# Kernel optimization log

Measured on AMD Instinct MI355X. Metric: run time of the kernel, lower is better.

## Reference

```python
"""One inference step of a hybrid decoder trunk (DEPTH layers, here 1) serving a prompt group and a sample group with shared weights.

Each layer: RMSNorm -> one combined input projection whose columns are partitioned among
  (A) native sparse attention (NSA): compressed-block, top-k selected-block (gathered) and sliding-window branches,
      each with its own K/V projection, combined by per-head sigmoid gates, T5 relative-position bias on all logits;
  (B) HGRN2 gated linear recurrence with state expansion (per-token exact, evaluated in chunks);
  each branch widened with a SiLU gate path, projected to D_MODEL, merged by per-channel sigmoid gates,
  one output projection, residual add. One final RMSNorm.

Inputs:
  x_prompt (BATCH, SEQ, D_MODEL), x_sample (DEC_BATCH, DEC_SEQ, D_MODEL)
  cache_cmp_k / cache_cmp_v / cache_sel_k / cache_sel_v : (DEPTH, N_POOL, PAGE_SIZE, NSA_KV, NSA_HD), paged full K/V rows
  state_win_k / state_win_v : (DEPTH, DEC_BATCH, WIN_BUF, NSA_KV, NSA_HD), WIN_BUF = min(WINDOW, PAST_LEN)
  state_hgrn : (DEPTH, DEC_BATCH, HG_HEADS, HG_DK, HG_DV)
  page_table : (DEC_BATCH, N_PAGES) int32, N_PAGES = PAST_LEN // PAGE_SIZE
Output tuple:
  (y_prompt (BATCH, SEQ, D_MODEL), y_sample (DEC_BATCH, DEC_SEQ, D_MODEL),
   p_cmp_k, p_cmp_v, p_sel_k, p_sel_v : (DEPTH, BATCH, SEQ, NSA_KV, NSA_HD) new K/V rows of the prompt,
   p_win_k, p_win_v : (DEPTH, BATCH, min(WINDOW, SEQ), NSA_KV, NSA_HD) window buffers left by the prompt,
   p_hgrn : (DEPTH, BATCH, HG_HEADS, HG_DK, HG_DV) final recurrent state of the prompt,
   s_cmp_k, s_cmp_v, s_sel_k, s_sel_v : (DEPTH, DEC_BATCH, DEC_SEQ, NSA_KV, NSA_HD) new K/V rows of the sample tokens,
   s_win_k, s_win_v : (DEPTH, DEC_BATCH, WIN_BUF, NSA_KV, NSA_HD) updated window buffers,
   s_hgrn : (DEPTH, DEC_BATCH, HG_HEADS, HG_DK, HG_DV) updated recurrent state)
"""
import math
import jax, jax.numpy as jnp
from jax import lax
import numpy as np

D_MODEL = 1024
BATCH = 8
SEQ = 2048
DEPTH = 1
DEC_BATCH = 128
DEC_SEQ = 4
PAST_LEN = 2048
PAGE_SIZE = 128

NSA_HEADS = 8
NSA_KV = 2
NSA_HD = 64
NSA_REP = NSA_HEADS // NSA_KV
CMP_LEN = 32
CMP_STRIDE = 16
CMP_HID = 64
SEL_BLOCK = 64
SEL_TOPN = 8
WINDOW = 512
Q_BLOCK = 128
HG_HEADS = 4
HG_DK = 128
HG_DV = 128
HG_CHUNK = 64
N_BUCKETS = 32
MAX_DIST = 128
EPS = 1e-6
NEG = -1e30
FORCED = 1e9

A_WIDTH = NSA_HEADS * NSA_HD
A_KV = NSA_KV * NSA_HD
B_WIDTH = HG_HEADS * HG_DV
B_KEY = HG_HEADS * HG_DK
SPLIT_SIZES = (A_WIDTH, 6 * A_KV, 3 * NSA_HEADS, A_WIDTH, B_KEY, B_KEY, B_WIDTH, B_WIDTH, D_MODEL, D_MODEL)
IN_COLS = sum(SPLIT_SIZES)


def rmsnorm(x, g):
    x32 = x.astype(jnp.float32)
    return x32 * lax.rsqrt(jnp.mean(x32 * x32, axis=-1, keepdims=True) + EPS) * g.astype(jnp.float32)


def t5_bucket(rel):
    n = jnp.maximum(rel, 0)
    exact = N_BUCKETS // 2
    nf = jnp.maximum(n, 1).astype(jnp.float32)
    large = exact + (jnp.log(nf / exact) / math.log(MAX_DIST / exact) * (N_BUCKETS - exact)).astype(jnp.int32)
    large = jnp.minimum(large, N_BUCKETS - 1)
    return jnp.where(n < exact, n, large)


def masked_softmax(s, mask):
    s = jnp.where(mask, s.astype(jnp.float32), NEG)
    p = jax.nn.softmax(s, axis=-1)
    return jnp.where(mask, p, 0.0)


def compress(kv, pos, w1, w2):
    B, L = kv.shape[:2]
    nc = (L - CMP_LEN) // CMP_STRIDE + 1
    idx = np.arange(nc)[:, None] * CMP_STRIDE + np.arange(CMP_LEN)[None, :]
    blk = kv[:, idx] + pos[:, None, :]
    blk = jnp.swapaxes(blk, 2, 3).reshape(B, nc, NSA_KV, CMP_LEN * NSA_HD)
    out = jax.nn.silu(blk @ w1) @ w2
    end = jnp.asarray(np.arange(nc) * CMP_STRIDE + CMP_LEN - 1, jnp.int32)
    return out, end


def cover_matrix(nc, nb):
    cs = np.arange(nc) * CMP_STRIDE
    ce = cs + CMP_LEN
    bs = np.arange(nb) * SEL_BLOCK
    be = bs + SEL_BLOCK
    ov = np.clip(np.minimum(ce[:, None], be[None, :]) - np.maximum(cs[:, None], bs[None, :]), 0, None) / CMP_STRIDE
    return jnp.asarray(ov, jnp.float32)


def nsa_context(kc, vc, ks, vs, pos_k, w1_k, w2_k, pos_v, w1_v, w2_v):
    B, L = kc.shape[:2]
    k_cmp, cend = compress(kc, pos_k, w1_k, w2_k)
    v_cmp, _ = compress(vc, pos_v, w1_v, w2_v)
    pad = (-L) % SEL_BLOCK
    nb = (L + pad) // SEL_BLOCK
    padw = ((0, 0), (0, pad), (0, 0), (0, 0))
    ks_blk = jnp.pad(ks, padw).reshape(B, nb, SEL_BLOCK, NSA_KV, NSA_HD)
    vs_blk = jnp.pad(vs, padw).reshape(B, nb, SEL_BLOCK, NSA_KV, NSA_HD)
    return (k_cmp, v_cmp, cend, cover_matrix(k_cmp.shape[1], nb), ks_blk, vs_blk)


def nsa_attend(q, gates, qpos, kc, vc, cmp_end, cover, ks_blk, vs_blk, kw, vw, kwpos, rel_bias):
    B, T = q.shape[:2]
    qg = q.reshape(B, T, NSA_KV, NSA_REP, NSA_HD).transpose(0, 2, 3, 1, 4) * (NSA_HD ** -0.5)
    table = rel_bias.T.reshape(NSA_KV, NSA_REP, N_BUCKETS)
    sc = jnp.einsum('bgrtd,bngd->bgrtn', qg, kc) + table[:, :, t5_bucket(qpos[:, None] - cmp_end[None, :])]
    pc = masked_softmax(sc, cmp_end[None, :] <= qpos[:, None])
    o_cmp = jnp.einsum('bgrtn,bngd->bgrtd', pc, vc)
    imp = jnp.einsum('bgrtn,nj->bgtj', pc, cover)
    nb = ks_blk.shape[1]
    j = jnp.arange(nb)[None, :]
    cur = (qpos // SEL_BLOCK)[:, None]
    valid = j * SEL_BLOCK <= qpos[:, None]
    forced = (j == 0) | (j == cur) | (j == cur - 1)
    score = jnp.where(valid, jnp.where(forced, FORCED, imp), -1.0)
    _, idx = lax.top_k(score, min(SEL_TOPN, nb))
    n_sel = idx.shape[-1]
    sel_ok = idx * SEL_BLOCK <= qpos[None, None, :, None]
    b_ix = jnp.arange(B)[:, None, None, None]
    g_ix = jnp.arange(NSA_KV)[None, :, None, None]
    ksg = ks_blk.transpose(0, 3, 1, 2, 4)[b_ix, g_ix, idx]
    vsg = vs_blk.transpose(0, 3, 1, 2, 4)[b_ix, g_ix, idx]
    kpos = idx[..., None] * SEL_BLOCK + jnp.arange(SEL_BLOCK)
    ms = (kpos <= qpos[None, None, :, None, None]) & sel_ok[..., None]
    bk = t5_bucket(qpos[None, None, :, None, None] - kpos)
    bias_s = table[jnp.arange(NSA_KV).reshape(1, NSA_KV, 1, 1, 1, 1),
                   jnp.arange(NSA_REP).reshape(1, 1, NSA_REP, 1, 1, 1), bk[:, :, None]]
    ss = jnp.einsum('bgrtd,bgtnsd->bgrtns', qg, ksg) + bias_s
    nk = n_sel * SEL_BLOCK
    ps = masked_softmax(ss.reshape(B, NSA_KV, NSA_REP, T, nk), ms.reshape(B, NSA_KV, 1, T, nk))
    o_sel = jnp.einsum('bgrtk,bgtkd->bgrtd', ps, vsg.reshape(B, NSA_KV, T, nk, NSA_HD))
    rel_w = qpos[:, None] - kwpos[None, :]
    mw = (rel_w >= 0) & (rel_w < WINDOW) & (kwpos[None, :] >= 0)
    sw = jnp.einsum('bgrtd,blgd->bgrtl', qg, kw) + table[:, :, t5_bucket(rel_w)]
    o_win = jnp.einsum('bgrtl,blgd->bgrtd', masked_softmax(sw, mw), vw)
    g = jax.nn.sigmoid(gates.astype(jnp.float32)).reshape(B, T, 3, NSA_KV, NSA_REP).transpose(2, 0, 3, 4, 1)[..., None]
    o = g[0] * o_cmp + g[1] * o_sel + g[2] * o_win
    return o.transpose(0, 3, 1, 2, 4).reshape(B, T, A_WIDTH)


def hgrn2_scan(q, k, v, g, S0):
    B, T, H, _ = q.shape
    C = math.gcd(T, HG_CHUNK)
    nC = T // C
    def to_chunks(a):
        return a.reshape(B, nC, C, H, a.shape[-1]).transpose(1, 0, 3, 2, 4)
    tri = jnp.tril(jnp.ones((C, C), bool))[:, :, None]
    def step(S, xs):
        qc, kc, vc, gc = xs
        G = jnp.cumsum(gc, axis=2)
        o_inter = jnp.einsum('bhtd,bhde->bhte', qc * jnp.exp(G), S)
        D = jnp.where(tri, G[:, :, :, None, :] - G[:, :, None, :, :], -jnp.inf)
        A = jnp.einsum('bhtd,bhtsd,bhsd->bhts', qc, jnp.exp(D), kc)
        o = o_inter + jnp.einsum('bhts,bhse->bhte', A, vc)
        Gl = G[:, :, -1, :]
        S = jnp.exp(Gl)[..., None] * S + jnp.einsum('bhsd,bhse->bhde', kc * jnp.exp(Gl[:, :, None, :] - G), vc)
        return S, o
    S, o = lax.scan(step, S0, (to_chunks(q), to_chunks(k), to_chunks(v), to_chunks(g)))
    return o.transpose(1, 0, 3, 2, 4).reshape(B, T, H, -1), S


def hgrn2_branch(qB, fB, iB, zB, S0, lb, norm_g):
    B, T, _ = qB.shape
    shp = (B, T, HG_HEADS, HG_DK)
    lbh = lb.reshape(HG_HEADS, HG_DK)
    f = lbh + (1.0 - lbh) * jax.nn.sigmoid(fB.astype(jnp.float32).reshape(shp))
    o, S = hgrn2_scan(qB.astype(jnp.float32).reshape(shp), 1.0 - f,
                      iB.astype(jnp.float32).reshape(B, T, HG_HEADS, HG_DV), jnp.log(f), S0)
    o = o * lax.rsqrt(jnp.mean(o * o, axis=-1, keepdims=True) + EPS)
    return o.reshape(B, T, B_WIDTH) * norm_g * jax.nn.silu(zB), S


def project_inputs(x, norm_g, w_in):
    offs = np.cumsum(SPLIT_SIZES)[:-1].tolist()
    return jnp.split(rmsnorm(x, norm_g) @ w_in, offs, axis=-1)


def merge_out(x, oA, oB, mA, mB, w_ba, w_bb, w_out):
    y = jax.nn.sigmoid(mA) * (oA @ w_ba) + jax.nn.sigmoid(mB) * (oB @ w_bb)
    return x + y @ w_out


def layer_prompt(x, norm_g, w_in, pos_k, w1_k, w2_k, pos_v, w1_v, w2_v, rel_bias, lb, hg_norm_g, w_ba, w_bb, w_out):
    B, T, _ = x.shape
    qA, kvA, gA, zA, qB, fB, iB, zB, mA, mB = project_inputs(x, norm_g, w_in)
    q = qA.reshape(B, T, NSA_HEADS, NSA_HD)
    kc, vc, ks, vs, kw, vw = [a.reshape(B, T, NSA_KV, NSA_HD) for a in jnp.split(kvA, 6, axis=-1)]
    ctx = nsa_context(kc, vc, ks, vs, pos_k, w1_k, w2_k, pos_v, w1_v, w2_v)
    padw = ((0, 0), (WINDOW, 0), (0, 0), (0, 0))
    kw_pad = jnp.pad(kw, padw)
    vw_pad = jnp.pad(vw, padw)
    nq = T // Q_BLOCK
    qb = jnp.swapaxes(q.reshape(B, nq, Q_BLOCK, NSA_HEADS, NSA_HD), 0, 1)
    gb = jnp.swapaxes(gA.reshape(B, nq, Q_BLOCK, 3 * NSA_HEADS), 0, 1)
    def one_block(args):
        q_i, g_i, b = args
        start = b * Q_BLOCK
        qpos = start + jnp.arange(Q_BLOCK)
        kwb = lax.dynamic_slice_in_dim(kw_pad, start, WINDOW + Q_BLOCK, axis=1)
        vwb = lax.dynamic_slice_in_dim(vw_pad, start, WINDOW + Q_BLOCK, axis=1)
        kwpos = start - WINDOW + jnp.arange(WINDOW + Q_BLOCK)
        return nsa_attend(q_i, g_i, qpos, *ctx, kwb, vwb, kwpos, rel_bias)
    oA = lax.map(one_block, (qb, gb, jnp.arange(nq)))
    oA = jnp.swapaxes(oA, 0, 1).reshape(B, T, A_WIDTH) * jax.nn.silu(zA)
    S0 = jnp.zeros((B, HG_HEADS, HG_DK, HG_DV), jnp.float32)
    oB, S = hgrn2_branch(qB, fB, iB, zB, S0, lb, hg_norm_g)
    h = merge_out(x, oA, oB, mA, mB, w_ba, w_bb, w_out)
    wb = min(WINDOW, T)
    return h, (kc, vc, ks, vs, kw[:, T - wb:], vw[:, T - wb:], S)


def layer_sample(x, ck, cv, sk, sv, wk, wv, S0, page_table, norm_g, w_in, pos_k, w1_k, w2_k, pos_v, w1_v, w2_v,
                 rel_bias, lb, hg_norm_g, w_ba, w_bb, w_out):
    B, T, _ = x.shape
    qA, kvA, gA, zA, qB, fB, iB, zB, mA, mB = project_inputs(x, norm_g, w_in)
    q = qA.reshape(B, T, NSA_HEADS, NSA_HD)
    kc, vc, ks, vs, kw, vw = [a.reshape(B, T, NSA_KV, NSA_HD) for a in jnp.split(kvA, 6, axis=-1)]
    def with_past(cache, new):
        past = cache[page_table].reshape(B, -1, NSA_KV, NSA_HD)
        return jnp.concatenate([past, new], axis=1)
    ctx = nsa_context(with_past(ck, kc), with_past(cv, vc), with_past(sk, ks), with_past(sv, vs),
                      pos_k, w1_k, w2_k, pos_v, w1_v, w2_v)
    wb = wk.shape[1]
    kw_all = jnp.concatenate([wk, kw], axis=1)
    vw_all = jnp.concatenate([wv, vw], axis=1)
    kwpos = PAST_LEN - wb + jnp.arange(wb + T)
    qpos = PAST_LEN + jnp.arange(T)
    oA = nsa_attend(q, gA, qpos, *ctx, kw_all, vw_all, kwpos, rel_bias) * jax.nn.silu(zA)
    oB, S = hgrn2_branch(qB, fB, iB, zB, S0.astype(jnp.float32), lb, hg_norm_g)
    h = merge_out(x, oA, oB, mA, mB, w_ba, w_bb, w_out)
    return h, (kc, vc, ks, vs, kw_all[:, T:], vw_all[:, T:], S)


def setup_inputs(seed: int = 0) -> dict:
    key = jax.random.key(seed)
    k = jax.random.split(key, 32)
    n_pages = PAST_LEN // PAGE_SIZE
    n_pool = (DEC_BATCH * n_pages * 5) // 4
    win_buf = min(WINDOW, PAST_LEN)
    def nrm(kk, shape, s):
        return jax.random.normal(kk, shape, jnp.float32) * s
    pshape = (DEPTH, n_pool, PAGE_SIZE, NSA_KV, NSA_HD)
    wshape = (DEPTH, DEC_BATCH, win_buf, NSA_KV, NSA_HD)
    page_table = jax.random.permutation(k[9], n_pool)[:DEC_BATCH * n_pages].reshape(DEC_BATCH, n_pages).astype(jnp.int32)
    return {
        'x_prompt': nrm(k[0], (BATCH, SEQ, D_MODEL), 1.0),
        'x_sample': nrm(k[1], (DEC_BATCH, DEC_SEQ, D_MODEL), 1.0),
        'cache_cmp_k': nrm(k[2], pshape, 1.0),
        'cache_cmp_v': nrm(k[3], pshape, 1.0),
        'cache_sel_k': nrm(k[4], pshape, 1.0),
        'cache_sel_v': nrm(k[5], pshape, 1.0),
        'state_win_k': nrm(k[6], wshape, 1.0),
        'state_win_v': nrm(k[7], wshape, 1.0),
        'state_hgrn': nrm(k[8], (DEPTH, DEC_BATCH, HG_HEADS, HG_DK, HG_DV), 1.0),
        'page_table': page_table,
        'norm_g': 1.0 + nrm(k[10], (DEPTH, D_MODEL), 0.02),
        'w_in': nrm(k[11], (DEPTH, D_MODEL, IN_COLS), D_MODEL ** -0.5),
        'cmp_pos_k': nrm(k[12], (DEPTH, CMP_LEN, NSA_HD), 0.5),
        'cmp_w1_k': nrm(k[13], (DEPTH, CMP_LEN * NSA_HD, CMP_HID), (CMP_LEN * NSA_HD) ** -0.5),
        'cmp_w2_k': nrm(k[14], (DEPTH, CMP_HID, NSA_HD), 1.5 * CMP_HID ** -0.5),
        'cmp_pos_v': nrm(k[15], (DEPTH, CMP_LEN, NSA_HD), 0.5),
        'cmp_w1_v': nrm(k[16], (DEPTH, CMP_LEN * NSA_HD, CMP_HID), (CMP_LEN * NSA_HD) ** -0.5),
        'cmp_w2_v': nrm(k[17], (DEPTH, CMP_HID, NSA_HD), 1.5 * CMP_HID ** -0.5),
        'rel_bias': nrm(k[18], (N_BUCKETS, NSA_HEADS), 0.5),
        'hg_lower': nrm(k[19], (DEPTH + 1, B_KEY), 1.0),
        'hg_norm_g': 1.0 + nrm(k[20], (DEPTH, B_WIDTH), 0.02),
        'w_branch_a': nrm(k[21], (DEPTH, A_WIDTH, D_MODEL), A_WIDTH ** -0.5),
        'w_branch_b': nrm(k[22], (DEPTH, B_WIDTH, D_MODEL), B_WIDTH ** -0.5),
        'w_out': nrm(k[23], (DEPTH, D_MODEL, D_MODEL), D_MODEL ** -0.5),
        'final_g': 1.0 + nrm(k[24], (D_MODEL,), 0.02),
    }


def reference(x_prompt, x_sample, cache_cmp_k, cache_cmp_v, cache_sel_k, cache_sel_v, state_win_k, state_win_v,
              state_hgrn, page_table, norm_g, w_in, cmp_pos_k, cmp_w1_k, cmp_w2_k, cmp_pos_v, cmp_w1_v, cmp_w2_v,
              rel_bias, hg_lower, hg_norm_g, w_branch_a, w_branch_b, w_out, final_g):
    lower = jnp.cumsum(jax.nn.softmax(hg_lower.astype(jnp.float32), axis=0), axis=0)
    hp, hs = x_prompt, x_sample
    p_list, s_list = [], []
    for l in range(DEPTH):
        hp, st_p = layer_prompt(hp, norm_g[l], w_in[l], cmp_pos_k[l], cmp_w1_k[l], cmp_w2_k[l], cmp_pos_v[l],
                                cmp_w1_v[l], cmp_w2_v[l], rel_bias, lower[l], hg_norm_g[l],
                                w_branch_a[l], w_branch_b[l], w_out[l])
        hs, st_s = layer_sample(hs, cache_cmp_k[l], cache_cmp_v[l], cache_sel_k[l], cache_sel_v[l],
                                state_win_k[l], state_win_v[l], state_hgrn[l], page_table,
                                norm_g[l], w_in[l], cmp_pos_k[l], cmp_w1_k[l], cmp_w2_k[l], cmp_pos_v[l],
                                cmp_w1_v[l], cmp_w2_v[l], rel_bias, lower[l], hg_norm_g[l],
                                w_branch_a[l], w_branch_b[l], w_out[l])
        p_list.append(st_p)
        s_list.append(st_s)
    p_cmp_k, p_cmp_v, p_sel_k, p_sel_v, p_win_k, p_win_v, p_hgrn = [jnp.stack(s, axis=0) for s in zip(*p_list)]
    s_cmp_k, s_cmp_v, s_sel_k, s_sel_v, s_win_k, s_win_v, s_hgrn = [jnp.stack(s, axis=0) for s in zip(*s_list)]
    y_prompt = rmsnorm(hp, final_g).astype(x_prompt.dtype)
    y_sample = rmsnorm(hs, final_g).astype(x_sample.dtype)
    return (y_prompt, y_sample, p_cmp_k, p_cmp_v, p_sel_k, p_sel_v, p_win_k, p_win_v, p_hgrn,
            s_cmp_k, s_cmp_v, s_sel_k, s_sel_v, s_win_k, s_win_v, s_hgrn)
```

## Files before the change

### kernel.hip

```cpp
#include <hip/hip_runtime.h>
#include <hip/hip_cooperative_groups.h>
#include <cstdio>
namespace cg = cooperative_groups;

#define DI __device__ __forceinline__
typedef unsigned short u16;
typedef __attribute__((ext_vector_type(8))) short bf16x8;
typedef __attribute__((ext_vector_type(4))) short s16x4;
typedef __attribute__((ext_vector_type(16))) float f32x16;
typedef __attribute__((ext_vector_type(4))) float f32x4;
typedef __attribute__((ext_vector_type(2))) float f32x2;
typedef __attribute__((ext_vector_type(2))) __bf16 bf16x2v;
#define MFMA32(a, b, c) __builtin_amdgcn_mfma_f32_32x32x16_bf16((a), (b), (c), 0, 0, 0)
#define MFMA16(a, b, c) __builtin_amdgcn_mfma_f32_16x16x32_bf16((a), (b), (c), 0, 0, 0)

constexpr int D_MODEL = 1024, BATCH = 8, SEQ = 2048, DEC_BATCH = 128, DEC_SEQ = 4, PAST = 2048;
constexpr int NTP = BATCH * SEQ;
constexpr int NTS = DEC_BATCH * DEC_SEQ;
constexpr int NT = NTP + NTS;
constexpr int IN_COLS = 5912, NPAD = 6016;
constexpr int NSEQ = BATCH + DEC_BATCH;

constexpr size_t O_YP = 0;
constexpr size_t O_YS = O_YP + (size_t)NTP * 1024;
constexpr size_t O_PCK = O_YS + (size_t)NTS * 1024;
constexpr size_t O_PWK = O_PCK + 4 * (size_t)NTP * 128;
constexpr size_t O_PHG = O_PWK + 2 * (size_t)BATCH * 512 * 128;
constexpr size_t O_SCK = O_PHG + (size_t)BATCH * 4 * 128 * 128;
constexpr size_t O_SWK = O_SCK + 4 * (size_t)NTS * 128;
constexpr size_t O_SHG = O_SWK + 2 * (size_t)DEC_BATCH * 512 * 128;
constexpr size_t O_END = O_SHG + (size_t)DEC_BATCH * 4 * 128 * 128;

constexpr size_t al256(size_t x) { return (x + 255) & ~(size_t)255; }
constexpr size_t W_WINT = 0;
constexpr size_t W_WBAT = al256(W_WINT + (size_t)NPAD * 1024 * 2);
constexpr size_t W_WBBT = al256(W_WBAT + (size_t)1024 * 512 * 2);
constexpr size_t W_WOUTT = al256(W_WBBT + (size_t)1024 * 512 * 2);
constexpr size_t W_W1T = al256(W_WOUTT + (size_t)1024 * 1024 * 2);
constexpr size_t W_C1 = al256(W_W1T + (size_t)2 * 128 * 1024 * 2);
constexpr size_t W_XN = al256(W_C1 + 2 * 64 * 4);
constexpr size_t W_Q = al256(W_XN + (size_t)NT * 1024 * 2);
constexpr size_t W_KV = al256(W_Q + (size_t)NT * 512 * 2);
constexpr size_t W_VST = al256(W_KV + (size_t)6 * NT * 128 * 2);
constexpr size_t W_VWT = al256(W_VST + (size_t)8 * 2 * 64 * 2048 * 2);
constexpr size_t W_GATE = al256(W_VWT + (size_t)8 * 2 * 64 * 2048 * 2);
constexpr size_t W_ZA = al256(W_GATE + (size_t)NT * 24 * 4);
constexpr size_t W_QB = al256(W_ZA + (size_t)NT * 512 * 2);
constexpr size_t W_KB = al256(W_QB + (size_t)NT * 512 * 2);
constexpr size_t W_GB = al256(W_KB + (size_t)NT * 512 * 2);
constexpr size_t W_VB = al256(W_GB + (size_t)NT * 512 * 4);
constexpr size_t W_ZB = al256(W_VB + (size_t)NT * 512 * 2);
constexpr size_t W_SA = al256(W_ZB + (size_t)NT * 512 * 2);
constexpr size_t W_SB = al256(W_SA + (size_t)NT * 1024 * 2);
constexpr size_t W_KCMP = al256(W_SB + (size_t)NT * 1024 * 2);
constexpr size_t W_VCMP = al256(W_KCMP + (size_t)NSEQ * 2 * 128 * 64 * 2);
constexpr size_t W_VCMPT = al256(W_VCMP + (size_t)NSEQ * 2 * 128 * 64 * 2);
constexpr size_t W_OA = al256(W_VCMPT + (size_t)8 * 2 * 64 * 128 * 2);
constexpr size_t W_OB = al256(W_OA + (size_t)NT * 512 * 2);
constexpr size_t W_Y = al256(W_OB + (size_t)NT * 512 * 2);
constexpr size_t W_SS = al256(W_Y + (size_t)NT * 1024 * 2);
constexpr size_t W_ORAW = al256(W_SS + (size_t)NT * 16 * 4);
constexpr size_t W_OSS = al256(W_ORAW + (size_t)NTP * 512 * 4);
constexpr size_t W_QG = al256(W_OSS + (size_t)NTP * 8 * 4);
constexpr size_t W_DST = al256(W_QG + (size_t)NTP * 512 * 2);
constexpr size_t W_DEC = al256(W_DST + (size_t)1024 * 128 * 128 * 4);
constexpr size_t W_SPT = al256(W_DEC + (size_t)1024 * 128 * 4);
constexpr size_t W_BAR = al256(W_SPT + (size_t)1024 * 128 * 128 * 2);
constexpr size_t W_END = al256(W_BAR + 3456 * 4);

struct Params {
  const float* x_prompt; const float* x_sample;
  const float* cck; const float* ccv; const float* csk; const float* csv;
  const float* swk; const float* swv; const float* shg; const int* pt;
  const float* norm_g; const float* w_in;
  const float* pos_k; const float* w1_k; const float* w2_k;
  const float* pos_v; const float* w1_v; const float* w2_v;
  const float* rel_bias; const float* hg_lower; const float* hg_norm_g;
  const float* w_ba; const float* w_bb; const float* w_out; const float* final_g;
  float* out; char* ws;
};

DI unsigned pk2(float a, float b) { f32x2 v = {a, b}; bf16x2v r = __builtin_convertvector(v, bf16x2v); return __builtin_bit_cast(unsigned, r); }
DI u16 f2bf(float a) { return (u16)(pk2(a, 0.f) & 0xffffu); }
DI float bf2f(u16 v) { return __uint_as_float(((unsigned)v) << 16); }
DI float bflo(unsigned v) { return __uint_as_float(v << 16); }
DI float bfhi(unsigned v) { return __uint_as_float(v & 0xffff0000u); }
DI float sigmoidf_(float x) { return 1.f / (1.f + __expf(-x)); }
DI float siluf_(float x) { return x / (1.f + __expf(-x)); }
DI int otid() { int t = threadIdx.x; asm volatile("" : "+v"(t)); return t; }
DI int crow(int reg, int h) { return (reg & 3) + 8 * (reg >> 2) + 4 * h; }
DI float wave_sum(float v) {
#pragma unroll
  for (int o = 32; o >= 1; o >>= 1) v += __shfl_xor(v, o);
  return v;
}
DI float wave_max(float v) {
#pragma unroll
  for (int o = 32; o >= 1; o >>= 1) v = fmaxf(v, __shfl_xor(v, o));
  return v;
}

__device__ const unsigned char T5B[128] = {
  0,1,2,3,4,5,6,7,8,9,10,11,12,13,14,15,
  16,16,16,17,17,18,18,18,19,19,19,20,20,20,20,21,
  21,21,21,22,22,22,22,22,23,23,23,23,23,23,24,24,
  24,24,24,24,25,25,25,25,25,25,25,26,26,26,26,26,
  26,26,26,27,27,27,27,27,27,27,27,27,27,28,28,28,
  28,28,28,28,28,28,28,29,29,29,29,29,29,29,29,29,
  29,29,29,30,30,30,30,30,30,30,30,30,30,30,30,30,
  30,31,31,31,31,31,31,31,31,31,31,31,31,31,31,31};

DI void transpose_tile(const float* __restrict__ src, int ldsrc, int K, int N, int k0, int n0,
                       u16* __restrict__ dst, int lddst, int dst_row_off, int dst_k0, int winperm, float* tl) {
  const int tid = threadIdx.x;
  __syncthreads();
  {
    const int n = tid & 63, kb = tid >> 6;
#pragma unroll
    for (int i = 0; i < 16; ++i) {
      const int kk = kb + 4 * i;
      float v = 0.f;
      if (n0 + n < N && k0 + kk < K) v = src[(size_t)(k0 + kk) * ldsrc + n0 + n];
      tl[kk * 65 + n] = v;
    }
  }
  __syncthreads();
  {
    const int k = (tid & 31) * 2, nb = tid >> 5;
#pragma unroll
    for (int i = 0; i < 8; ++i) {
      const int nn = nb + 8 * i;
      int n = n0 + nn;
      if (n < N) {
        if (winperm) n = (n < 1280) ? n : ((n < 1304) ? (5888 + n - 1280) : (n - 24));
        const unsigned v = pk2(tl[k * 65 + nn], tl[(k + 1) * 65 + nn]);
        *(unsigned*)(dst + (size_t)(dst_row_off + n) * lddst + dst_k0 + k) = v;
      }
    }
  }
}

constexpr int P0_WIN = 16 * 93;
constexpr int P0_WBA = 8 * 16, P0_WBB = 8 * 16, P0_WOUT = 16 * 16, P0_W1 = 32 * 2;
constexpr int P0_TR = P0_WIN + P0_WBA + P0_WBB + P0_WOUT + P0_W1;
constexpr int P0_C1 = 2;
constexpr int P0_NORM = NT / 4;
constexpr int P0_WCP = 2 * DEC_BATCH;
constexpr int P0_PAD = NPAD - IN_COLS;
constexpr int P0_TOTAL = P0_TR + P0_C1 + P0_NORM + P0_WCP + P0_PAD;

DI void phase0_item(const Params& p, int it, char* lds) {
  const int tid = threadIdx.x, lane = tid & 63, wave = tid >> 6;
  float* tl = (float*)lds;
  if (it < P0_TR) {
    if (it < P0_WIN) {
      const int kt = it / 93, nt = it % 93;
      transpose_tile(p.w_in, IN_COLS, 1024, IN_COLS, kt * 64, nt * 64, (u16*)(p.ws + W_WINT), 1024, 0, kt * 64, 1, tl);
      return;
    }
    it -= P0_WIN;
    if (it < P0_WBA) { const int kt = it / 16, nt = it % 16;
      transpose_tile(p.w_ba, 1024, 512, 1024, kt * 64, nt * 64, (u16*)(p.ws + W_WBAT), 512, 0, kt * 64, 0, tl); return; }
    it -= P0_WBA;
    if (it < P0_WBB) { const int kt = it / 16, nt = it % 16;
      transpose_tile(p.w_bb, 1024, 512, 1024, kt * 64, nt * 64, (u16*)(p.ws + W_WBBT), 512, 0, kt * 64, 0, tl); return; }
    it -= P0_WBB;
    if (it < P0_WOUT) { const int kt = it / 16, nt = it % 16;
      transpose_tile(p.w_out, 1024, 1024, 1024, kt * 64, nt * 64, (u16*)(p.ws + W_WOUTT), 1024, 0, kt * 64, 0, tl); return; }
    it -= P0_WOUT;
    { const int kv = it >> 5, kt = it & 31;
      const float* w1 = kv ? p.w1_v : p.w1_k;
      transpose_tile(w1, 64, 2048, 64, kt * 64, 0, (u16*)(p.ws + W_W1T) + (size_t)kv * 128 * 1024, 1024,
                     (kt >= 16) ? 64 : 0, (kt & 15) * 64, 0, tl); return; }
  }
  it -= P0_TR;
  if (it < P0_C1) {
    const float* pos = it ? p.pos_v : p.pos_k; const float* w1 = it ? p.w1_v : p.w1_k;
    const int j = tid & 63, part = tid >> 6;
    float s = 0.f;
    for (int i = part * 512; i < part * 512 + 512; ++i) s += pos[i] * w1[(size_t)i * 64 + j];
    __syncthreads();
    tl[part * 64 + j] = s;
    __syncthreads();
    if (tid < 64) ((float*)(p.ws + W_C1))[it * 64 + tid] = tl[tid] + tl[64 + tid] + tl[128 + tid] + tl[192 + tid];
    return;
  }
  it -= P0_C1;
  if (it < P0_NORM) {
    const int row = it * 4 + wave;
    const float* x = (row < NTP) ? (p.x_prompt + (size_t)row * 1024) : (p.x_sample + (size_t)(row - NTP) * 1024);
    float4 v[4]; float ss = 0.f;
#pragma unroll
    for (int i = 0; i < 4; ++i) { v[i] = *(const float4*)(x + (i * 64 + lane) * 4); ss += v[i].x * v[i].x + v[i].y * v[i].y + v[i].z * v[i].z + v[i].w * v[i].w; }
    ss = wave_sum(ss);
    const float rs = rsqrtf(ss * (1.f / 1024.f) + 1e-6f);
    u16* xn = (u16*)(p.ws + W_XN) + (size_t)row * 1024;
#pragma unroll
    for (int i = 0; i < 4; ++i) {
      const float4 g = *(const float4*)(p.norm_g + (i * 64 + lane) * 4);
      uint2 o; o.x = pk2(v[i].x * rs * g.x, v[i].y * rs * g.y); o.y = pk2(v[i].z * rs * g.z, v[i].w * rs * g.w);
      *(uint2*)(xn + (i * 64 + lane) * 4) = o;
    }
    return;
  }
  it -= P0_NORM;
  if (it < P0_WCP) {
    const int kv = it / DEC_BATCH, b = it % DEC_BATCH;
    const float4* src = (const float4*)((kv ? p.swv : p.swk) + ((size_t)b * 512 + 4) * 128);
    float4* dst = (float4*)(p.out + O_SWK + (size_t)kv * DEC_BATCH * 512 * 128 + (size_t)b * 512 * 128);
    for (int i = tid; i < 508 * 32; i += 256) dst[i] = src[i];
    return;
  }
  it -= P0_WCP;
  { u16* d = (u16*)(p.ws + W_WINT) + (size_t)(IN_COLS + it) * 1024; *(uint2*)(d + tid * 4) = make_uint2(0u, 0u); }
}

constexpr int GST = 72;
struct LoadBf16 {
  const u16* base; int ld;
  DI uint4 load(int row, int ch, int kt) const { return *(const uint4*)(base + (size_t)row * ld + kt * 64 + ch * 8); }
};
struct LoadCellBf16 {
  const u16* base;
  DI uint4 load(int row, int ch, int kt) const { return *(const uint4*)(base + (size_t)(row * 16 + kt) * 128 + ch * 8); }
};
struct LoadCellPage {
  const float* cache; const int* pt; int g;
  DI uint4 load(int row, int ch, int kt) const {
    const int pos = row * 16 + kt; const int page = pt[pos >> 7];
    const float* s = cache + (((size_t)page * 128 + (pos & 127)) * 2 + g) * 64 + ch * 8;
    const float4 a = *(const float4*)s, b = *(const float4*)(s + 4);
    uint4 r; r.x = pk2(a.x, a.y); r.y = pk2(a.z, a.w); r.z = pk2(b.x, b.y); r.w = pk2(b.z, b.w); return r;
  }
};

template <int NI, class AL, class BL>
DI void gemm_main(f32x16 (&acc)[2][NI], const AL& al, const BL& bl, int nkt, char* lds) {
  u16* sA = (u16*)lds; u16* sB = sA + 128 * GST;
  const int tid = otid(), lane = tid & 63, wave = tid >> 6, wm = wave >> 1, wn = wave & 1;
  const int lrow = tid >> 3, lch = tid & 7, r = lane & 31, h = lane >> 5;
  uint4 ra[4], rb[2 * NI];
#pragma unroll
  for (int i = 0; i < 4; ++i) ra[i] = al.load(lrow + 32 * i, lch, 0);
#pragma unroll
  for (int i = 0; i < 2 * NI; ++i) rb[i] = bl.load(lrow + 32 * i, lch, 0);
  for (int kt = 0; kt < nkt; ++kt) {
    __syncthreads();
#pragma unroll
    for (int i = 0; i < 4; ++i) *(uint4*)(sA + (lrow + 32 * i) * GST + lch * 8) = ra[i];
#pragma unroll
    for (int i = 0; i < 2 * NI; ++i) *(uint4*)(sB + (lrow + 32 * i) * GST + lch * 8) = rb[i];
    __syncthreads();
    if (kt + 1 < nkt) {
#pragma unroll
      for (int i = 0; i < 4; ++i) ra[i] = al.load(lrow + 32 * i, lch, kt + 1);
#pragma unroll
      for (int i = 0; i < 2 * NI; ++i) rb[i] = bl.load(lrow + 32 * i, lch, kt + 1);
    }
#pragma unroll
    for (int s = 0; s < 4; ++s) {
      bf16x8 a[2], bb[NI];
#pragma unroll
      for (int mi = 0; mi < 2; ++mi) a[mi] = *(const bf16x8*)(sA + (wm * 64 + mi * 32 + r) * GST + s * 16 + 8 * h);
#pragma unroll
      for (int ni = 0; ni < NI; ++ni) bb[ni] = *(const bf16x8*)(sB + (wn * 32 * NI + ni * 32 + r) * GST + s * 16 + 8 * h);
#pragma unroll
      for (int mi = 0; mi < 2; ++mi)
#pragma unroll
        for (int ni = 0; ni < NI; ++ni) acc[mi][ni] = MFMA32(a[mi], bb[ni], acc[mi][ni]);
    }
  }
}
template <int NI>
DI void zero_acc(f32x16 (&acc)[2][NI]) {
#pragma unroll
  for (int a = 0; a < 2; ++a)
#pragma unroll
    for (int b = 0; b < NI; ++b)
#pragma unroll
      for (int i = 0; i < 16; ++i) acc[a][b][i] = 0.f;
}

constexpr int G1_MT = NT / 128, G1_NT = NPAD / 128;
constexpr int P1_GEMM = G1_MT * G1_NT;
constexpr int P1_CMP = DEC_BATCH * 2 * 2;
constexpr int P1_TOTAL = P1_CMP + P1_GEMM;

DI void proj_tile(const Params& p, int tm, int tn, char* lds) {
  f32x16 acc[2][2]; zero_acc<2>(acc);
  LoadBf16 al{(const u16*)(p.ws + W_XN) + (size_t)tm * 128 * 1024, 1024};
  LoadBf16 bl{(const u16*)(p.ws + W_WINT) + (size_t)tn * 128 * 1024, 1024};
  gemm_main<2>(acc, al, bl, 16, lds);
  const int tid = otid(), lane = tid & 63, wave = tid >> 6, wm = wave >> 1, wn = wave & 1, r = lane & 31, h = lane >> 5;
  const bool samp = tm >= 128;
#pragma unroll
  for (int mi = 0; mi < 2; ++mi)
#pragma unroll
    for (int ni = 0; ni < 2; ++ni) {
      const int c = wn * 64 + ni * 32 + r;
      const int row0 = tm * 128 + wm * 64 + mi * 32;
      if (tn < 4) {
        u16* d = (u16*)(p.ws + W_Q) + tn * 128 + c;
#pragma unroll
        for (int i = 0; i < 16; ++i) d[(size_t)(row0 + crow(i, h)) * 512] = f2bf(acc[mi][ni][i] * 0.125f);
      } else if (tn < 10) {
        const int kvg = tn - 4;
        u16* d = (u16*)(p.ws + W_KV) + (size_t)kvg * NT * 128 + c;
#pragma unroll
        for (int i = 0; i < 16; ++i) {
          const int row = row0 + crow(i, h); const float v = acc[mi][ni][i];
          d[(size_t)row * 128] = f2bf(v);
          if (!samp) {
            if (kvg < 4) p.out[O_PCK + (size_t)kvg * NTP * 128 + (size_t)row * 128 + c] = v;
            else { const int t = row & 2047, b = row >> 11;
              if (t >= 1536) p.out[O_PWK + (size_t)(kvg - 4) * BATCH * 512 * 128 + ((size_t)b * 512 + t - 1536) * 128 + c] = v; }
          } else {
            const int srow = row - NTP;
            if (kvg < 4) p.out[O_SCK + (size_t)kvg * NTS * 128 + (size_t)srow * 128 + c] = v;
            else p.out[O_SWK + (size_t)(kvg - 4) * DEC_BATCH * 512 * 128 + ((size_t)(srow >> 2) * 512 + 508 + (srow & 3)) * 128 + c] = v;
          }
        }
        if (!samp && (kvg == 3 || kvg == 5)) {
          u16* vt = (u16*)(p.ws + (kvg == 3 ? W_VST : W_VWT));
          const int b = row0 >> 11, t0 = row0 & 2047, g = c >> 6, dd = c & 63;
          u16* drow = vt + ((size_t)(b * 2 + g) * 64 + dd) * 2048 + t0;
#pragma unroll
          for (int q = 0; q < 4; ++q) {
            uint2 o; o.x = pk2(acc[mi][ni][4 * q], acc[mi][ni][4 * q + 1]); o.y = pk2(acc[mi][ni][4 * q + 2], acc[mi][ni][4 * q + 3]);
            *(uint2*)(drow + 8 * q + 4 * h) = o;
          }
        }
      } else if (tn < 14 || (tn >= 26 && tn < 30)) {
        const bool isA = tn < 14; const int cc = (isA ? tn - 10 : tn - 26) * 128 + c;
        u16* d = (u16*)(p.ws + (isA ? W_ZA : W_ZB)) + cc;
#pragma unroll
        for (int i = 0; i < 16; ++i) d[(size_t)(row0 + crow(i, h)) * 512] = f2bf(siluf_(acc[mi][ni][i]));
      } else if (tn < 18 || (tn >= 22 && tn < 26)) {
        const bool isQ = tn < 18; const int cc = (isQ ? tn - 14 : tn - 22) * 128 + c;
        u16* d = (u16*)(p.ws + (isQ ? W_QB : W_VB)) + cc;
#pragma unroll
        for (int i = 0; i < 16; ++i) d[(size_t)(row0 + crow(i, h)) * 512] = f2bf(acc[mi][ni][i]);
      } else if (tn < 22) {
        const int cc = (tn - 18) * 128 + c;
        const float a0 = p.hg_lower[cc], a1 = p.hg_lower[512 + cc];
        const float lb = 1.f / (1.f + __expf(a1 - a0));
        u16* dk = (u16*)(p.ws + W_KB) + cc; float* dg = (float*)(p.ws + W_GB) + cc;
#pragma unroll
        for (int i = 0; i < 16; ++i) {
          const size_t row = row0 + crow(i, h);
          const float sg = sigmoidf_(acc[mi][ni][i]);
          const float f = lb + (1.f - lb) * sg;
          dg[row * 512] = __logf(f);
          dk[row * 512] = f2bf((1.f - lb) * (1.f - sg));
        }
      } else if (tn < 46) {
        const bool isA = tn < 38; const int cc = (isA ? tn - 30 : tn - 38) * 128 + c;
        u16* d = (u16*)(p.ws + (isA ? W_SA : W_SB)) + cc;
#pragma unroll
        for (int i = 0; i < 16; ++i) d[(size_t)(row0 + crow(i, h)) * 1024] = f2bf(sigmoidf_(acc[mi][ni][i]));
      } else {
        if (c < 24) {
          float* d = (float*)(p.ws + W_GATE) + c;
#pragma unroll
          for (int i = 0; i < 16; ++i) d[(size_t)(row0 + crow(i, h)) * 24] = sigmoidf_(acc[mi][ni][i]);
        }
      }
    }
}

template <class AL>
DI void comp_tile(const Params& p, const AL& al, int seq, int g, int kv, char* lds) {
  f32x16 acc[2][2]; zero_acc<2>(acc);
  LoadBf16 bl{(const u16*)(p.ws + W_W1T) + (size_t)kv * 128 * 1024, 1024};
  gemm_main<2>(acc, al, bl, 16, lds);
  const int tid = otid(), lane = tid & 63, wave = tid >> 6, wm = wave >> 1, wn = wave & 1, r = lane & 31, h = lane >> 5;
  float* T = (float*)lds;
  float* w2s = T + 128 * 65;
  const float* c1 = (const float*)(p.ws + W_C1) + kv * 64;
  const float* w2 = kv ? p.w2_v : p.w2_k;
  __syncthreads();
  for (int i = tid; i < 4096; i += 256) w2s[i] = w2[i];
  if (wn == 1) {
#pragma unroll
    for (int mi = 0; mi < 2; ++mi)
#pragma unroll
      for (int ni = 0; ni < 2; ++ni)
#pragma unroll
        for (int i = 0; i < 16; ++i) T[(wm * 64 + mi * 32 + crow(i, h)) * 65 + ni * 32 + r] = acc[mi][ni][i];
  }
  __syncthreads();
  if (wn == 0) {
#pragma unroll
    for (int mi = 0; mi < 2; ++mi)
#pragma unroll
      for (int ni = 0; ni < 2; ++ni)
#pragma unroll
        for (int i = 0; i < 16; ++i) {
          const int n = wm * 64 + mi * 32 + crow(i, h), j = ni * 32 + r;
          float hv = 0.f;
          if (n < 127) hv = siluf_(acc[mi][ni][i] + T[(n + 1) * 65 + j] + c1[j]);
          acc[mi][ni][i] = hv;
        }
  }
  __syncthreads();
  if (wn == 0) {
#pragma unroll
    for (int mi = 0; mi < 2; ++mi)
#pragma unroll
      for (int ni = 0; ni < 2; ++ni)
#pragma unroll
        for (int i = 0; i < 16; ++i) T[(wm * 64 + mi * 32 + crow(i, h)) * 65 + ni * 32 + r] = acc[mi][ni][i];
  }
  __syncthreads();
  {
    const int n = tid >> 1, eh = tid & 1;
    float o[32];
#pragma unroll
    for (int e = 0; e < 32; ++e) o[e] = 0.f;
#pragma unroll 2
    for (int j = 0; j < 64; ++j) {
      const float hv = T[n * 65 + j];
#pragma unroll
      for (int e = 0; e < 32; ++e) o[e] += hv * w2s[j * 64 + eh * 32 + e];
    }
    u16* dst = (u16*)(p.ws + (kv ? W_VCMP : W_KCMP)) + ((size_t)(seq * 2 + g) * 128 + n) * 64 + eh * 32;
#pragma unroll
    for (int e = 0; e < 32; e += 2) *(unsigned*)(dst + e) = pk2(o[e], o[e + 1]);
    if (kv == 1 && seq < BATCH) {
      u16* dt = (u16*)(p.ws + W_VCMPT) + ((size_t)(seq * 2 + g) * 64 + eh * 32) * 128 + n;
#pragma unroll
      for (int e = 0; e < 32; ++e) dt[(size_t)e * 128] = f2bf(o[e]);
    }
  }
  __syncthreads();
}

DI void phase1_item(const Params& p, int it, char* lds) {
  if (it < P1_CMP) {
    const int kv = it & 1, g = (it >> 1) & 1, b = it >> 2;
    LoadCellPage al{kv ? p.ccv : p.cck, p.pt + b * 16, g};
    comp_tile(p, al, BATCH + b, g, kv, lds);
    return;
  }
  it -= P1_CMP;
  const int tm = it / G1_NT, tn = it % G1_NT;
  proj_tile(p, tm, tn, lds);
}


DI void hgrn_sample_item(const Params& p, int it, char* lds) {
  const int b = it >> 2, h = it & 3, tid = otid(), lane = tid & 63, wave = tid >> 6;
  float* sf = (float*)lds; float* sk = sf + 512; float* sq = sk + 512; float* sv = sq + 512; float* so = sv + 512;
  __syncthreads();
  for (int i = tid; i < 512; i += 256) {
    const int t = i >> 7, c = i & 127; const size_t off = (size_t)(NTP + b * 4 + t) * 512 + h * 128 + c;
    sf[i] = __expf(((const float*)(p.ws + W_GB))[off]);
    sk[i] = bf2f(((const u16*)(p.ws + W_KB))[off]);
    sq[i] = bf2f(((const u16*)(p.ws + W_QB))[off]);
    sv[i] = bf2f(((const u16*)(p.ws + W_VB))[off]);
  }
  __syncthreads();
  const int e = tid & 127, dh = tid >> 7;
  const float* S0 = p.shg + (size_t)(b * 4 + h) * 128 * 128;
  float* S1 = p.out + O_SHG + (size_t)(b * 4 + h) * 128 * 128;
  const float v0 = sv[e], v1 = sv[128 + e], v2 = sv[256 + e], v3 = sv[384 + e];
  float o0 = 0.f, o1 = 0.f, o2 = 0.f, o3 = 0.f;
#pragma unroll 4
  for (int d = dh * 64; d < dh * 64 + 64; ++d) {
    float st = S0[(size_t)d * 128 + e];
    st = sf[d] * st + sk[d] * v0;             o0 += sq[d] * st;
    st = sf[128 + d] * st + sk[128 + d] * v1; o1 += sq[128 + d] * st;
    st = sf[256 + d] * st + sk[256 + d] * v2; o2 += sq[256 + d] * st;
    st = sf[384 + d] * st + sk[384 + d] * v3; o3 += sq[384 + d] * st;
    S1[(size_t)d * 128 + e] = st;
  }
  so[(dh * 4 + 0) * 128 + e] = o0; so[(dh * 4 + 1) * 128 + e] = o1; so[(dh * 4 + 2) * 128 + e] = o2; so[(dh * 4 + 3) * 128 + e] = o3;
  __syncthreads();
  {
    const int t = wave; const size_t row = (size_t)(NTP + b * 4 + t);
    const float a0 = so[t * 128 + lane] + so[(4 + t) * 128 + lane];
    const float a1 = so[t * 128 + 64 + lane] + so[(4 + t) * 128 + 64 + lane];
    const float ss = wave_sum(a0 * a0 + a1 * a1);
    const float rs = rsqrtf(ss * (1.f / 128.f) + 1e-6f);
    const u16* zb = (const u16*)(p.ws + W_ZB) + row * 512 + h * 128; u16* ob = (u16*)(p.ws + W_OB) + row * 512 + h * 128;
    ob[lane] = f2bf(a0 * rs * p.hg_norm_g[h * 128 + lane] * bf2f(zb[lane]));
    ob[64 + lane] = f2bf(a1 * rs * p.hg_norm_g[h * 128 + 64 + lane] * bf2f(zb[64 + lane]));
  }
}

typedef __attribute__((address_space(3))) s16x4 lds_s16x4;
DI s16x4 tr_read(const u16* ptr) { return __builtin_amdgcn_ds_read_tr16_b64_v4i16((lds_s16x4*)ptr); }
DI bf16x8 cat8(s16x4 lo, s16x4 hi) { return __builtin_shufflevector(lo, hi, 0, 1, 2, 3, 4, 5, 6, 7); }
constexpr int HST = 136;

DI void hgrn_h1_item(const Params& p, int it, char* lds) {
  const int c = it & 31, h = (it >> 5) & 3, b = it >> 7;
  const int tid = otid(), lane = tid & 63, w = __builtin_amdgcn_readfirstlane(tid >> 6), half = tid >> 7;
  const int c16 = lane & 15, hq = lane >> 4, tq = c16 >> 2, tp = c16 & 3;
  const int d = tid & 127, col = h * 128 + d;
  u16* Qe = (u16*)lds; u16* Ke = Qe + 64 * HST; u16* Vv = Ke + 64 * HST; u16* Am = Vv + 64 * HST;
  float* Rr = (float*)(Am + 64 * 72); float* G63 = Rr + 128;
  const u16* qB = (const u16*)(p.ws + W_QB); const u16* kB = (const u16*)(p.ws + W_KB); const u16* vB = (const u16*)(p.ws + W_VB);
  const float* gB = (const float*)(p.ws + W_GB);
  const size_t tok0 = (size_t)b * 2048 + c * 64;
  __syncthreads();
  float G[32];
  {
    float run = 0.f;
#pragma unroll
    for (int i = 0; i < 32; ++i) { run += gB[(tok0 + half * 32 + i) * 512 + col]; G[i] = run; }
    if (half == 0) Rr[d] = run;
  }
#pragma unroll
  for (int i = 0; i < 4; ++i) {
    const int idx = tid + 256 * i, s_ = idx >> 4, cc = idx & 15;
    *(uint4*)(Vv + s_ * HST + cc * 8) = *(const uint4*)(vB + (tok0 + s_) * 512 + h * 128 + cc * 8);
  }
  __syncthreads();
  {
    const float R = Rr[d];
    const float base = half ? R : 0.f;
    u16* qg = (u16*)(p.ws + W_QG);
#pragma unroll
    for (int i = 0; i < 32; ++i) {
      const int t = half * 32 + i;
      const float gt = base + G[i];
      const float q = bf2f(qB[(tok0 + t) * 512 + col]), k = bf2f(kB[(tok0 + t) * 512 + col]);
      const float dq = fminf(fmaxf(gt - R, -80.f), 80.f);
      Qe[t * HST + d] = f2bf(q * __expf(dq));
      Ke[t * HST + d] = f2bf(k * __expf(-dq));
      qg[(tok0 + t) * 512 + col] = f2bf(q * __expf(gt));
    }
    if (half == 1) G63[d] = base + G[31];
  }
  __syncthreads();
  for (int j = 0; j <= w; ++j) {
    f32x4 x = f32x4{0.f, 0.f, 0.f, 0.f};
#pragma unroll
    for (int ks = 0; ks < 4; ++ks) {
      const bf16x8 a = *(const bf16x8*)(Qe + (16 * w + c16) * HST + ks * 32 + 8 * hq);
      const bf16x8 bb = *(const bf16x8*)(Ke + (16 * j + c16) * HST + ks * 32 + 8 * hq);
      x = MFMA16(a, bb, x);
    }
#pragma unroll
    for (int r = 0; r < 4; ++r) {
      const bool ok = (j < w) || (c16 <= 4 * hq + r);
      Am[(16 * w + 4 * hq + r) * 72 + 16 * j + c16] = f2bf(ok ? x[r] : 0.f);
    }
  }
  if ((w & 1) == 0) {
#pragma unroll
    for (int r = 0; r < 4; ++r) Am[(16 * w + 4 * hq + r) * 72 + 16 * (w + 1) + c16] = 0;
  }
  __syncthreads();
  bf16x8 vf[2][2];
#pragma unroll
  for (int ks = 0; ks < 2; ++ks)
#pragma unroll
    for (int et = 0; et < 2; ++et) {
      const u16* base = Vv + (32 * ks + 8 * hq + tq) * HST + 32 * w + 16 * et + 4 * tp;
      vf[ks][et] = cat8(tr_read(base), tr_read(base + 4 * HST));
    }
  {
    f32x4 o[4][2];
#pragma unroll
    for (int tt = 0; tt < 4; ++tt)
#pragma unroll
      for (int et = 0; et < 2; ++et) o[tt][et] = f32x4{0.f, 0.f, 0.f, 0.f};
#pragma unroll
    for (int tt = 0; tt < 4; ++tt)
#pragma unroll
      for (int ks = 0; ks <= (tt >> 1); ++ks) {
        const bf16x8 a = *(const bf16x8*)(Am + (16 * tt + c16) * 72 + 32 * ks + 8 * hq);
#pragma unroll
        for (int et = 0; et < 2; ++et) o[tt][et] = MFMA16(a, vf[ks][et], o[tt][et]);
      }
    float* oraw = (float*)(p.ws + W_ORAW);
#pragma unroll
    for (int tt = 0; tt < 4; ++tt)
#pragma unroll
      for (int et = 0; et < 2; ++et)
#pragma unroll
        for (int r = 0; r < 4; ++r) oraw[(tok0 + 16 * tt + 4 * hq + r) * 512 + h * 128 + 32 * w + 16 * et + c16] = o[tt][et][r];
  }
  float* dst = (float*)(p.ws + W_DST) + (size_t)it * 128 * 128;
#pragma unroll
  for (int dt = 0; dt < 8; ++dt) {
    bf16x8 kt[2];
#pragma unroll
    for (int ks = 0; ks < 2; ++ks) {
      const u16* base = Ke + (32 * ks + 8 * hq + tq) * HST + 16 * dt + 4 * tp;
      kt[ks] = cat8(tr_read(base), tr_read(base + 4 * HST));
    }
    f32x4 sc2;
#pragma unroll
    for (int r = 0; r < 4; ++r) sc2[r] = __expf(G63[16 * dt + 4 * hq + r] - Rr[16 * dt + 4 * hq + r]);
#pragma unroll
    for (int et = 0; et < 2; ++et) {
      f32x4 dd = f32x4{0.f, 0.f, 0.f, 0.f};
      dd = MFMA16(kt[0], vf[0][et], dd); dd = MFMA16(kt[1], vf[1][et], dd);
      *(float4*)(dst + (size_t)(32 * w + 16 * et + c16) * 128 + 16 * dt + 4 * hq) = make_float4(dd[0] * sc2[0], dd[1] * sc2[1], dd[2] * sc2[2], dd[3] * sc2[3]);
    }
  }
  if (tid < 128) ((float*)(p.ws + W_DEC))[(size_t)it * 128 + tid] = __expf(G63[tid]);
}

constexpr int H2_ITEMS = 8 * 4 * 128 * 32 / 256;
DI void hgrn_h2_item(const Params& p, int it) {
  const int gt = it * 256 + threadIdx.x, bh = gt >> 12, e = (gt >> 5) & 127, dq = gt & 31;
  const float* dst = (const float*)(p.ws + W_DST); const float* dec = (const float*)(p.ws + W_DEC); u16* spt = (u16*)(p.ws + W_SPT);
  float4 s = make_float4(0.f, 0.f, 0.f, 0.f);
#pragma unroll 4
  for (int c = 0; c < 32; ++c) {
    const size_t idx = ((size_t)(bh * 32 + c) * 128 + e) * 128 + dq * 4;
    const float4 d4 = *(const float4*)(dst + idx);
    const float4 k4 = *(const float4*)(dec + (size_t)(bh * 32 + c) * 128 + dq * 4);
    *(uint2*)(spt + idx) = make_uint2(pk2(s.x, s.y), pk2(s.z, s.w));
    s.x = k4.x * s.x + d4.x; s.y = k4.y * s.y + d4.y; s.z = k4.z * s.z + d4.z; s.w = k4.w * s.w + d4.w;
  }
  float* So = p.out + O_PHG + (size_t)bh * 128 * 128;
  So[(size_t)(dq * 4 + 0) * 128 + e] = s.x; So[(size_t)(dq * 4 + 1) * 128 + e] = s.y;
  So[(size_t)(dq * 4 + 2) * 128 + e] = s.z; So[(size_t)(dq * 4 + 3) * 128 + e] = s.w;
}

DI void hgrn_h3_item(const Params& p, int it) {
  const int c = it & 31, h = (it >> 5) & 3, b = it >> 7;
  const int tid = otid(), lane = tid & 63, w = tid >> 6, c16 = lane & 15, hq = lane >> 4;
  const size_t tok0 = (size_t)b * 2048 + c * 64 + 16 * w;
  const u16* qg = (const u16*)(p.ws + W_QG) + (tok0 + c16) * 512 + h * 128 + 8 * hq;
  bf16x8 af[4];
#pragma unroll
  for (int ks = 0; ks < 4; ++ks) af[ks] = *(const bf16x8*)(qg + 32 * ks);
  const float* oraw = (const float*)(p.ws + W_ORAW) + (tok0 + 4 * hq) * 512 + h * 128 + c16;
  const u16* spt = (const u16*)(p.ws + W_SPT) + ((size_t)it * 128 + c16) * 128 + 8 * hq;
  f32x4 acc[8];
#pragma unroll
  for (int et = 0; et < 8; ++et) {
#pragma unroll
    for (int r = 0; r < 4; ++r) acc[et][r] = oraw[(size_t)r * 512 + 16 * et];
#pragma unroll
    for (int ks = 0; ks < 4; ++ks) {
      const bf16x8 bfr = *(const bf16x8*)(spt + (size_t)(16 * et) * 128 + 32 * ks);
      acc[et] = MFMA16(af[ks], bfr, acc[et]);
    }
  }
  const u16* zb = (const u16*)(p.ws + W_ZB) + (tok0 + 4 * hq) * 512 + h * 128 + c16;
  u16* ob = (u16*)(p.ws + W_OB) + (tok0 + 4 * hq) * 512 + h * 128 + c16;
#pragma unroll
  for (int r = 0; r < 4; ++r) {
    float v = 0.f;
#pragma unroll
    for (int et = 0; et < 8; ++et) v += acc[et][r] * acc[et][r];
    v += __shfl_xor(v, 1); v += __shfl_xor(v, 2); v += __shfl_xor(v, 4); v += __shfl_xor(v, 8);
    const float rs = rsqrtf(v * (1.f / 128.f) + 1e-6f);
#pragma unroll
    for (int et = 0; et < 8; ++et)
      ob[(size_t)r * 512 + 16 * et] = f2bf(acc[et][r] * rs * p.hg_norm_g[h * 128 + 16 * et + c16] * bf2f(zb[(size_t)r * 512 + 16 * et]));
  }
}

template <int NR>
DI void sa_scores(const float* qrows_, const float4 (&kk)[16], float (&sc)[NR]) {
  const float* qrows = qrows_; asm volatile("" : "+v"(qrows));
#pragma unroll
  for (int r = 0; r < NR; ++r) {
    float a0 = 0.f, a1 = 0.f;
#pragma unroll
    for (int dq = 0; dq < 16; dq += 2) {
      const float4 q0 = *(const float4*)(qrows + r * 64 + dq * 4), q1 = *(const float4*)(qrows + r * 64 + dq * 4 + 4);
      a0 += q0.x * kk[dq].x + q0.y * kk[dq].y + q0.z * kk[dq].z + q0.w * kk[dq].w;
      a1 += q1.x * kk[dq + 1].x + q1.y * kk[dq + 1].y + q1.z * kk[dq + 1].z + q1.w * kk[dq + 1].w;
    }
    sc[r] = a0 + a1;
    asm volatile("" : "+v"(sc[r]) :: "memory");
  }
}
DI void sa_load_f32(const float* rowp, bool ok, float4 (&kk)[16]) {
#pragma unroll
  for (int i = 0; i < 16; ++i) kk[i] = ok ? ((const float4*)rowp)[i] : make_float4(0.f, 0.f, 0.f, 0.f);
}
template <int NR>
DI void sa_softmax(float* P, int nk, int row, int sub) {
  float m = -3.0e38f;
  for (int k = sub; k < nk; k += 16) m = fmaxf(m, P[k * NR + row]);
  m = fmaxf(m, __shfl_xor(m, 1)); m = fmaxf(m, __shfl_xor(m, 2)); m = fmaxf(m, __shfl_xor(m, 4)); m = fmaxf(m, __shfl_xor(m, 8));
  float l = 0.f;
  for (int k = sub; k < nk; k += 16) { const float sv = P[k * NR + row]; const float pv = (sv > -1.0e38f) ? __expf(sv - m) : 0.f; P[k * NR + row] = pv; l += pv; }
  l += __shfl_xor(l, 1); l += __shfl_xor(l, 2); l += __shfl_xor(l, 4); l += __shfl_xor(l, 8);
  const float inv = (l > 0.f) ? 1.f / l : 0.f;
  for (int k = sub; k < nk; k += 16) P[k * NR + row] *= inv;
}

DI void sample_attn_item(const Params& p, int it, char* lds) {
  const int b = it >> 1, g = it & 1, tid = otid(), lane = tid & 63, w = __builtin_amdgcn_readfirstlane(tid >> 6);
  float* qs = (float*)lds;
  float* Sc = qs + 1024;
  float* obuf = Sc + 9216;
  float* ofin = obuf + 4096;
  float* imp = ofin + 1024;
  int* sel = (int*)(imp + 4 * 33);
  float* btab = (float*)(sel + 32);
  __syncthreads();
  for (int i = tid; i < 1024; i += 256) { const int row = i >> 6, dd = i & 63, t = row >> 2, r = row & 3;
    qs[i] = bf2f(((const u16*)(p.ws + W_Q))[(size_t)(NTP + b * 4 + t) * 512 + (g * 4 + r) * 64 + dd]); }
  for (int i = tid; i < 4 * 129; i += 256) { const int r = i / 129, rel = i % 129; const int bk = rel < 128 ? T5B[rel] : 31; btab[i] = p.rel_bias[bk * 8 + g * 4 + r]; }
  __syncthreads();
  const int seq = BATCH + b;
  const float* gate = (const float*)(p.ws + W_GATE) + (size_t)(NTP + b * 4) * 24;
  const int srow = tid >> 4, ssub = tid & 15;
  if (w < 2) {
    const int n = 64 * w + lane; const bool okn = n < 127;
    float4 kk[16];
    const uint4* kp = (const uint4*)((const u16*)(p.ws + W_KCMP) + ((size_t)(seq * 2 + g) * 128 + n) * 64);
#pragma unroll
    for (int i = 0; i < 8; ++i) { const uint4 u = kp[i]; kk[2 * i] = make_float4(bflo(u.x), bfhi(u.x), bflo(u.y), bfhi(u.y)); kk[2 * i + 1] = make_float4(bflo(u.z), bfhi(u.z), bflo(u.w), bfhi(u.w)); }
    float sc[16]; sa_scores<16>(qs, kk, sc);
#pragma unroll
    for (int r = 0; r < 16; ++r) { const int rel = PAST + (r >> 2) - (16 * n + 31); sc[r] = okn ? sc[r] + btab[(r & 3) * 129 + (rel < 128 ? rel : 128)] : -3.0e38f; }
#pragma unroll
    for (int r4 = 0; r4 < 4; ++r4) *(float4*)(Sc + n * 16 + 4 * r4) = make_float4(sc[4 * r4], sc[4 * r4 + 1], sc[4 * r4 + 2], sc[4 * r4 + 3]);
  }
  __syncthreads();
  sa_softmax<16>(Sc, 128, srow, ssub);
  __syncthreads();
  {
    float o[16];
#pragma unroll
    for (int r = 0; r < 16; ++r) o[r] = 0.f;
    const u16* vc = (const u16*)(p.ws + W_VCMP) + (size_t)(seq * 2 + g) * 128 * 64 + lane;
    const int n1 = (32 * w + 32 < 127) ? 32 * w + 32 : 127;
#pragma unroll 8
    for (int n = 32 * w; n < n1; ++n) {
      const float v = bf2f(vc[(size_t)n * 64]);
#pragma unroll
      for (int r4 = 0; r4 < 4; ++r4) { const float4 p4 = *(const float4*)(Sc + n * 16 + 4 * r4); o[4 * r4] += p4.x * v; o[4 * r4 + 1] += p4.y * v; o[4 * r4 + 2] += p4.z * v; o[4 * r4 + 3] += p4.w * v; }
    }
#pragma unroll
    for (int r = 0; r < 16; ++r) obuf[(w * 16 + r) * 64 + lane] = o[r];
  }
  if (tid < 4 * 33) {
    const int t = tid / 33, j = tid % 33; float sm = 0.f;
    for (int u = -1; u <= 3; ++u) { const int n = 4 * j + u; if (n >= 0 && n < 127) { const float4 p4 = *(const float4*)(Sc + n * 16 + 4 * t); sm += (p4.x + p4.y + p4.z + p4.w) * ((u == -1 || u == 3) ? 1.f : 2.f); } }
    imp[tid] = sm;
  }
  __syncthreads();
  for (int i = tid; i < 1024; i += 256) { const int row = i >> 6; ofin[i] = gate[(row >> 2) * 24 + g * 4 + (row & 3)] * (obuf[i] + obuf[1024 + i] + obuf[2048 + i] + obuf[3072 + i]); }
  if (tid < 4) {
    const int t = tid; int* sl = sel + t * 8; sl[0] = 0; sl[1] = 31; sl[2] = 32;
    unsigned taken = 0u;
    for (int c = 0; c < 5; ++c) {
      float best = -1.f; int bi = 1;
      for (int j = 1; j <= 30; ++j) { const float v = imp[t * 33 + j]; if (!((taken >> j) & 1u) && v > best) { best = v; bi = j; } }
      taken |= 1u << bi; sl[3 + c] = bi;
    }
  }
  __syncthreads();
  {
    float* P = Sc + w * 2048;
    const int t = w; const int* sl = sel + t * 8;
    const float* fresh_k = p.out + O_SCK + 2 * (size_t)NTS * 128 + (size_t)(b * 4) * 128 + g * 64;
    const float* fresh_v = p.out + O_SCK + 3 * (size_t)NTS * 128 + (size_t)(b * 4) * 128 + g * 64;
    for (int jj = 0; jj < 8; ++jj) {
      const int blk = sl[jj];
      const float* kbase; bool okk;
      if (blk < 32) { const int page = p.pt[b * 16 + (blk >> 1)]; kbase = p.csk + (((size_t)page * 128 + (blk & 1) * 64) * 2 + g) * 64; okk = true; }
      else { kbase = fresh_k; okk = lane < 4; }
      float4 kk[16]; sa_load_f32(kbase + (size_t)(okk ? lane : 0) * 128, okk, kk);
      float sc[4]; sa_scores<4>(qs + 4 * t * 64, kk, sc);
      const int rel = PAST + t - (blk * 64 + lane);
      const bool ok = okk && rel >= 0;
      const int bi = rel < 0 ? 0 : (rel < 128 ? rel : 128);
      *(float4*)(P + (jj * 64 + lane) * 4) = make_float4(ok ? sc[0] + btab[bi] : -3.0e38f, ok ? sc[1] + btab[129 + bi] : -3.0e38f,
                                                        ok ? sc[2] + btab[258 + bi] : -3.0e38f, ok ? sc[3] + btab[387 + bi] : -3.0e38f);
    }
    __syncthreads();
    sa_softmax<4>(P, 512, lane >> 4, lane & 15);
    __syncthreads();
    float o[4] = {0.f, 0.f, 0.f, 0.f};
    for (int jj = 0; jj < 8; ++jj) {
      const int blk = sl[jj];
      const float* vbase; int ns;
      if (blk < 32) { const int page = p.pt[b * 16 + (blk >> 1)]; vbase = p.csv + (((size_t)page * 128 + (blk & 1) * 64) * 2 + g) * 64; ns = 64; }
      else { vbase = fresh_v; ns = 4; }
#pragma unroll 8
      for (int s_ = 0; s_ < ns; ++s_) {
        const float v = vbase[(size_t)s_ * 128 + lane];
        const float4 p4 = *(const float4*)(P + (jj * 64 + s_) * 4);
        o[0] += p4.x * v; o[1] += p4.y * v; o[2] += p4.z * v; o[3] += p4.w * v;
      }
    }
#pragma unroll
    for (int r = 0; r < 4; ++r) ofin[(4 * t + r) * 64 + lane] += gate[t * 24 + 8 + g * 4 + r] * o[r];
  }
  __syncthreads();
  {
    const float* fresh_k = p.out + O_SWK + ((size_t)b * 512 + 508) * 128 + g * 64;
    const float* fresh_v = p.out + O_SWK + (size_t)DEC_BATCH * 512 * 128 + ((size_t)b * 512 + 508) * 128 + g * 64;
    for (int j = w; j < 9; j += 4) {
      const int key = j * 64 + lane; const bool okk = key < 516;
      const float* rowp = (key < 512) ? (p.swk + ((size_t)b * 512 + key) * 128 + g * 64) : (fresh_k + (size_t)(okk ? key - 512 : 0) * 128);
      float4 kk[16]; sa_load_f32(rowp, okk, kk);
      float sc[16]; sa_scores<16>(qs, kk, sc);
#pragma unroll
      for (int r = 0; r < 16; ++r) {
        const int rel = PAST + (r >> 2) - (PAST - 512 + key);
        const bool ok = okk && rel >= 0 && rel < 512;
        sc[r] = ok ? sc[r] + btab[(r & 3) * 129 + (rel < 128 ? rel : 128)] : -3.0e38f;
      }
#pragma unroll
      for (int r4 = 0; r4 < 4; ++r4) *(float4*)(Sc + key * 16 + 4 * r4) = make_float4(sc[4 * r4], sc[4 * r4 + 1], sc[4 * r4 + 2], sc[4 * r4 + 3]);
    }
    __syncthreads();
    sa_softmax<16>(Sc, 576, srow, ssub);
    __syncthreads();
    float o[16];
#pragma unroll
    for (int r = 0; r < 16; ++r) o[r] = 0.f;
    const float* vst = p.swv + (size_t)b * 512 * 128 + g * 64 + lane;
#pragma unroll 4
    for (int key = 129 * w; key < 129 * w + 129; ++key) {
      const float v = (key < 512) ? vst[(size_t)key * 128] : fresh_v[(size_t)(key - 512) * 128 + lane];
#pragma unroll
      for (int r4 = 0; r4 < 4; ++r4) { const float4 p4 = *(const float4*)(Sc + key * 16 + 4 * r4); o[4 * r4] += p4.x * v; o[4 * r4 + 1] += p4.y * v; o[4 * r4 + 2] += p4.z * v; o[4 * r4 + 3] += p4.w * v; }
    }
#pragma unroll
    for (int r = 0; r < 16; ++r) obuf[(w * 16 + r) * 64 + lane] = o[r];
  }
  __syncthreads();
  for (int i = tid; i < 1024; i += 256) {
    const int row = i >> 6, dd = i & 63, t = row >> 2, r = row & 3, hd = g * 4 + r; const size_t tok = (size_t)(NTP + b * 4 + t);
    const float o = ofin[i] + gate[t * 24 + 16 + hd] * (obuf[i] + obuf[1024 + i] + obuf[2048 + i] + obuf[3072 + i]);
    ((u16*)(p.ws + W_OA))[tok * 512 + hd * 64 + dd] = f2bf(o * bf2f(((const u16*)(p.ws + W_ZA))[tok * 512 + hd * 64 + dd]));
  }
  __syncthreads();
}

constexpr int P2_HP = BATCH * 4 * 32;
constexpr int P2_CMP = BATCH * 2 * 2;
constexpr int P2_SA = DEC_BATCH * 2;
constexpr int P2_HS = DEC_BATCH * 4;
constexpr int P2_TOTAL = P2_HP + P2_CMP + P2_SA + P2_HS;
DI void phase2_item(const Params& p, int it, char* lds) {
  if (it < P2_SA) { sample_attn_item(p, it, lds); return; }
  it -= P2_SA;
  if (it < P2_CMP) {
    const int kv = it & 1, g = (it >> 1) & 1, b = it >> 2;
    LoadCellBf16 al{(const u16*)(p.ws + W_KV) + (size_t)kv * NT * 128 + (size_t)b * 2048 * 128 + g * 64};
    comp_tile(p, al, b, g, kv, lds); return;
  }
  it -= P2_CMP;
  if (it < P2_HP) { hgrn_h1_item(p, it, lds); return; }
  it -= P2_HP;
  hgrn_sample_item(p, it, lds);
}

constexpr int AKS = 72, AVS = 68, ACS = 132;
DI bf16x8 pack8(const f32x16& x, int s2) {
  uint4 u; u.x = pk2(x[8 * s2], x[8 * s2 + 1]); u.y = pk2(x[8 * s2 + 2], x[8 * s2 + 3]);
  u.z = pk2(x[8 * s2 + 4], x[8 * s2 + 5]); u.w = pk2(x[8 * s2 + 6], x[8 * s2 + 7]);
  return __builtin_bit_cast(bf16x8, u);
}
DI void zero16(f32x16& x) {
#pragma unroll
  for (int i = 0; i < 16; ++i) x[i] = 0.f;
}

template <bool WIN>
DI void attn_tile(const u16* Kt, const u16* Vt, const float* brel_r, const bf16x8 (&qf)[4], int qpos, int kpos0, bool lane_on,
                  float& m_run, float& l_run, f32x16 (&oacc)[2], int ql, int hh) {
  f32x16 sacc[2];
#pragma unroll
  for (int kt = 0; kt < 2; ++kt) {
    zero16(sacc[kt]);
#pragma unroll
    for (int ks = 0; ks < 4; ++ks) {
      const bf16x8 kf = *(const bf16x8*)(Kt + (32 * kt + ql) * AKS + 16 * ks + 8 * hh);
      sacc[kt] = MFMA32(kf, qf[ks], sacc[kt]);
    }
  }
  float mt = -1.0e30f;
#pragma unroll
  for (int kt = 0; kt < 2; ++kt)
#pragma unroll
    for (int i = 0; i < 16; ++i) {
      const int rel = qpos - (kpos0 + 32 * kt + crow(i, hh));
      const bool ok = lane_on && rel >= 0 && (!WIN || rel < 512);
      const float sv = sacc[kt][i] + brel_r[rel < 0 ? 0 : (rel < 128 ? rel : 128)];
      sacc[kt][i] = ok ? sv : -1.0e30f;
      mt = fmaxf(mt, sacc[kt][i]);
    }
  mt = fmaxf(mt, __shfl_xor(mt, 32));
  const float mn = fmaxf(m_run, mt);
  const float alpha = __expf(m_run - mn);
  m_run = mn;
  float ls = 0.f;
#pragma unroll
  for (int kt = 0; kt < 2; ++kt)
#pragma unroll
    for (int i = 0; i < 16; ++i) {
      const float pv = (sacc[kt][i] > -1.0e29f) ? __expf(sacc[kt][i] - mn) : 0.f;
      sacc[kt][i] = pv; ls += pv;
    }
  l_run = l_run * alpha + ls;
#pragma unroll
  for (int dt = 0; dt < 2; ++dt)
#pragma unroll
    for (int i = 0; i < 16; ++i) oacc[dt][i] *= alpha;
#pragma unroll
  for (int kt = 0; kt < 2; ++kt)
#pragma unroll
    for (int s2 = 0; s2 < 2; ++s2) {
      const bf16x8 pf = pack8(sacc[kt], s2);
#pragma unroll
      for (int dt = 0; dt < 2; ++dt) {
        const u16* vp = Vt + (32 * dt + ql) * AVS + 32 * kt + 16 * s2 + 4 * hh;
        const bf16x8 vf = cat8(*(const s16x4*)vp, *(const s16x4*)(vp + 8));
        oacc[dt] = MFMA32(vf, pf, oacc[dt]);
      }
    }
}

DI void attn_load_tile(u16* Kt, u16* Vt, const u16* ksrc  , const u16* vtsrc  ) {
  const int tid = otid();
#pragma unroll
  for (int i = 0; i < 2; ++i) {
    const int idx = tid + 256 * i, rw = idx >> 3, ch = idx & 7;
    *(uint4*)(Kt + rw * AKS + ch * 8) = *(const uint4*)(ksrc + (size_t)rw * 128 + ch * 8);
    const uint4 v = *(const uint4*)(vtsrc + (size_t)rw * 2048 + ch * 8);
    *(uint2*)(Vt + rw * AVS + ch * 8) = make_uint2(v.x, v.y);
    *(uint2*)(Vt + rw * AVS + ch * 8 + 4) = make_uint2(v.z, v.w);
  }
}

DI void prompt_attn_item(const Params& p, int it, char* lds) {
  const int qt = (it < 512) ? (63 - (it & 63)) : (it & 63), g = (it >> 6) & 1, b = (it >> 7) & 7;
  const int t0 = qt * 32;
  const int tid = otid(), lane = tid & 63, w = tid >> 6, ql = lane & 31, hh = lane >> 5, tl = ql >> 2, r = ql & 3;
  const int qpos = t0 + 8 * w + tl, head = g * 4 + r;
  const size_t tok = (size_t)b * 2048 + qpos;
  u16* Kt = (u16*)lds;
  u16* Vt = Kt + 128 * AKS;
  float* brel = (float*)(Vt + 64 * ACS);
  unsigned* wmask = (unsigned*)(brel + 4 * 129);
  const u16* Qb = (const u16*)(p.ws + W_Q);
  __syncthreads();
  for (int i = tid; i < 4 * 129; i += 256) { const int rr = i / 129, rel = i % 129; const int bk = rel < 128 ? T5B[rel] : 31; brel[i] = p.rel_bias[bk * 8 + g * 4 + rr]; }
  bf16x8 qf[4];
#pragma unroll
  for (int ks = 0; ks < 4; ++ks) qf[ks] = *(const bf16x8*)(Qb + tok * 512 + head * 64 + 16 * ks + 8 * hh);
  const float* gt = (const float*)(p.ws + W_GATE) + tok * 24;
  const float* brel_r = brel + r * 129;
  f32x16 of[2];
  unsigned selm;
  {
#pragma unroll
    for (int i = 0; i < 4; ++i) {
      const int idx = tid + 256 * i;
      { const int n = idx >> 3, ch = idx & 7;
        *(uint4*)(Kt + n * AKS + ch * 8) = *(const uint4*)((const u16*)(p.ws + W_KCMP) + ((size_t)(b * 2 + g) * 128 + n) * 64 + ch * 8); }
      { const int dd = idx >> 4, ch = idx & 15;
        const uint4 v = *(const uint4*)((const u16*)(p.ws + W_VCMPT) + ((size_t)(b * 2 + g) * 64 + dd) * 128 + ch * 8);
        *(uint2*)(Vt + dd * ACS + ch * 8) = make_uint2(v.x, v.y); *(uint2*)(Vt + dd * ACS + ch * 8 + 4) = make_uint2(v.z, v.w); }
    }
    __syncthreads();
    f32x16 sacc[4];
#pragma unroll
    for (int kt = 0; kt < 4; ++kt) {
      zero16(sacc[kt]);
#pragma unroll
      for (int ks = 0; ks < 4; ++ks) {
        const bf16x8 kf = *(const bf16x8*)(Kt + (32 * kt + ql) * AKS + 16 * ks + 8 * hh);
        sacc[kt] = MFMA32(kf, qf[ks], sacc[kt]);
      }
    }
    float mt = -1.0e30f;
#pragma unroll
    for (int kt = 0; kt < 4; ++kt)
#pragma unroll
      for (int i = 0; i < 16; ++i) {
        const int n = 32 * kt + crow(i, hh);
        const int rel = qpos - (16 * n + 31);
        const bool ok = rel >= 0 && n < 127;
        const float sv = sacc[kt][i] + brel_r[rel < 0 ? 0 : (rel < 128 ? rel : 128)];
        sacc[kt][i] = ok ? sv : -1.0e30f;
        mt = fmaxf(mt, sacc[kt][i]);
      }
    mt = fmaxf(mt, __shfl_xor(mt, 32));
    float ls = 0.f;
#pragma unroll
    for (int kt = 0; kt < 4; ++kt)
#pragma unroll
      for (int i = 0; i < 16; ++i) { const float pv = (sacc[kt][i] > -1.0e29f) ? __expf(sacc[kt][i] - mt) : 0.f; sacc[kt][i] = pv; ls += pv; }
    ls += __shfl_xor(ls, 32);
    const float inv = ls > 0.f ? 1.f / ls : 0.f;
#pragma unroll
    for (int kt = 0; kt < 4; ++kt)
#pragma unroll
      for (int i = 0; i < 16; ++i) sacc[kt][i] *= inv;
    f32x16 oc[2]; zero16(oc[0]); zero16(oc[1]);
#pragma unroll
    for (int kt = 0; kt < 4; ++kt)
#pragma unroll
      for (int s2 = 0; s2 < 2; ++s2) {
        const bf16x8 pf = pack8(sacc[kt], s2);
#pragma unroll
        for (int dt = 0; dt < 2; ++dt) {
          const u16* vp = Vt + (32 * dt + ql) * ACS + 32 * kt + 16 * s2 + 4 * hh;
          const bf16x8 vf = cat8(*(const s16x4*)vp, *(const s16x4*)(vp + 8));
          oc[dt] = MFMA32(vf, pf, oc[dt]);
        }
      }
    const float g0 = gt[head];
#pragma unroll
    for (int dt = 0; dt < 2; ++dt)
#pragma unroll
      for (int i = 0; i < 16; ++i) of[dt][i] = g0 * oc[dt][i];
    float im[16], cm[16];
#pragma unroll
    for (int kt = 0; kt < 4; ++kt)
#pragma unroll
      for (int q4 = 0; q4 < 4; ++q4) {
        const float p0 = sacc[kt][4 * q4], p1 = sacc[kt][4 * q4 + 1], p2 = sacc[kt][4 * q4 + 2], p3 = sacc[kt][4 * q4 + 3];
        im[4 * kt + q4] = 2.f * (p0 + p1 + p2) + p3; cm[4 * kt + q4] = p3;
      }
#pragma unroll
    for (int m = 0; m < 16; ++m) cm[m] = __shfl_xor(cm[m], 32);
#pragma unroll
    for (int m = 15; m >= 0; --m) im[m] += hh ? cm[m] : (m > 0 ? cm[m - 1] : 0.f);
#pragma unroll
    for (int m = 0; m < 16; ++m) { im[m] += __shfl_xor(im[m], 1); im[m] += __shfl_xor(im[m], 2); }
    float ev[16], od[16];
#pragma unroll
    for (int m = 0; m < 16; ++m) { const float ot = __shfl_xor(im[m], 32); ev[m] = hh ? ot : im[m]; od[m] = hh ? im[m] : ot; }
    const int cur = qpos >> 6;
    if (cur < 8) selm = (2u << cur) - 1u;
    else {
      selm = 1u | (1u << cur) | (1u << (cur - 1));
      for (int c = 0; c < 5; ++c) {
        float best = -1.f;
#pragma unroll
        for (int J = 0; J < 32; ++J) { const float v = (J <= cur && !((selm >> J) & 1u)) ? ((J & 1) ? od[J >> 1] : ev[J >> 1]) : -1.f; best = fmaxf(best, v); }
        int bi = 32;
#pragma unroll
        for (int J = 31; J >= 0; --J) { const float v = (J <= cur && !((selm >> J) & 1u)) ? ((J & 1) ? od[J >> 1] : ev[J >> 1]) : -1.f; if (v == best) bi = J; }
        if (best >= 0.f) selm |= 1u << bi;
      }
    }
    unsigned um = selm;
    um |= __shfl_xor(um, 4); um |= __shfl_xor(um, 8); um |= __shfl_xor(um, 16);
    if (lane == 0) wmask[w] = um;
  }
  __syncthreads();
  const unsigned un = wmask[0] | wmask[1] | wmask[2] | wmask[3];
  {
    float m_run = -1.0e30f, l_run = 0.f; f32x16 oacc[2]; zero16(oacc[0]); zero16(oacc[1]);
    const u16* ks = (const u16*)(p.ws + W_KV) + (size_t)2 * NT * 128 + (size_t)b * 2048 * 128 + g * 64;
    const u16* vt = (const u16*)(p.ws + W_VST) + (size_t)(b * 2 + g) * 64 * 2048;
    for (int j = 0; j < 32; ++j) {
      if (!((un >> j) & 1u)) continue;
      __syncthreads();
      attn_load_tile(Kt, Vt, ks + (size_t)j * 64 * 128, vt + j * 64);
      __syncthreads();
      const bool on = (selm >> j) & 1u;
      if (__ballot(on) != 0ull) attn_tile<false>(Kt, Vt, brel_r, qf, qpos, j * 64, on, m_run, l_run, oacc, ql, hh);
    }
    l_run += __shfl_xor(l_run, 32);
    const float sc = gt[8 + head] * (l_run > 0.f ? 1.f / l_run : 0.f);
#pragma unroll
    for (int dt = 0; dt < 2; ++dt)
#pragma unroll
      for (int i = 0; i < 16; ++i) of[dt][i] += sc * oacc[dt][i];
  }
  {
    float m_run = -1.0e30f, l_run = 0.f; f32x16 oacc[2]; zero16(oacc[0]); zero16(oacc[1]);
    const u16* kw = (const u16*)(p.ws + W_KV) + (size_t)4 * NT * 128 + (size_t)b * 2048 * 128 + g * 64;
    const u16* vt = (const u16*)(p.ws + W_VWT) + (size_t)(b * 2 + g) * 64 * 2048;
    const int jlo = (t0 >= 511) ? ((t0 - 511) >> 6) : 0, jhi = (t0 + 31) >> 6;
    for (int j = jlo; j <= jhi; ++j) {
      __syncthreads();
      attn_load_tile(Kt, Vt, kw + (size_t)j * 64 * 128, vt + j * 64);
      __syncthreads();
      attn_tile<true>(Kt, Vt, brel_r, qf, qpos, j * 64, true, m_run, l_run, oacc, ql, hh);
    }
    l_run += __shfl_xor(l_run, 32);
    const float sc = gt[16 + head] * (l_run > 0.f ? 1.f / l_run : 0.f);
#pragma unroll
    for (int dt = 0; dt < 2; ++dt)
#pragma unroll
      for (int i = 0; i < 16; ++i) of[dt][i] += sc * oacc[dt][i];
  }
  {
    const u16* za = (const u16*)(p.ws + W_ZA) + tok * 512 + head * 64; u16* oa = (u16*)(p.ws + W_OA) + tok * 512 + head * 64;
#pragma unroll
    for (int dt = 0; dt < 2; ++dt)
#pragma unroll
      for (int q4 = 0; q4 < 4; ++q4) {
        const int dd = 32 * dt + 8 * q4 + 4 * hh;
        const uint2 z = *(const uint2*)(za + dd);
        uint2 o; o.x = pk2(of[dt][4 * q4] * bflo(z.x), of[dt][4 * q4 + 1] * bfhi(z.x)); o.y = pk2(of[dt][4 * q4 + 2] * bflo(z.y), of[dt][4 * q4 + 3] * bfhi(z.y));
        *(uint2*)(oa + dd) = o;
      }
  }
}
constexpr int P3_FIN = BATCH * 4 * 32;
constexpr int P3_ATT = BATCH * 2 * 64;
constexpr int P3_TOTAL = P3_FIN + P3_ATT;

constexpr int P4_TOTAL = G1_MT * 16;
DI void merge_a_tile(const Params& p, int it, char* lds) {
  const int tm = it >> 4, tn = it & 15;
  f32x16 aa[2][1], ab[2][1]; zero_acc<1>(aa); zero_acc<1>(ab);
  { LoadBf16 al{(const u16*)(p.ws + W_OA) + (size_t)tm * 128 * 512, 512}; LoadBf16 bl{(const u16*)(p.ws + W_WBAT) + (size_t)tn * 64 * 512, 512}; gemm_main<1>(aa, al, bl, 8, lds); }
  { LoadBf16 al{(const u16*)(p.ws + W_OB) + (size_t)tm * 128 * 512, 512}; LoadBf16 bl{(const u16*)(p.ws + W_WBBT) + (size_t)tn * 64 * 512, 512}; gemm_main<1>(ab, al, bl, 8, lds); }
  const int tid = threadIdx.x, lane = tid & 63, wave = tid >> 6, wm = wave >> 1, wn = wave & 1, r = lane & 31, h = lane >> 5;
#pragma unroll
  for (int mi = 0; mi < 2; ++mi) {
    const int c = tn * 64 + wn * 32 + r;
#pragma unroll
    for (int i = 0; i < 16; ++i) {
      const size_t off = (size_t)(tm * 128 + wm * 64 + mi * 32 + crow(i, h)) * 1024 + c;
      const float y = bf2f(((const u16*)(p.ws + W_SA))[off]) * aa[mi][0][i] + bf2f(((const u16*)(p.ws + W_SB))[off]) * ab[mi][0][i];
      ((u16*)(p.ws + W_Y))[off] = f2bf(y);
    }
  }
}
constexpr int P5_TOTAL = G1_MT * 8;
DI void merge_b_tile(const Params& p, int it, char* lds) {
  const int tm = it >> 3, tn = it & 7;
  f32x16 acc[2][2]; zero_acc<2>(acc);
  LoadBf16 al{(const u16*)(p.ws + W_Y) + (size_t)tm * 128 * 1024, 1024}; LoadBf16 bl{(const u16*)(p.ws + W_WOUTT) + (size_t)tn * 128 * 1024, 1024};
  gemm_main<2>(acc, al, bl, 16, lds);
  const int tid = threadIdx.x, lane = tid & 63, wave = tid >> 6, wm = wave >> 1, wn = wave & 1, r = lane & 31, h = lane >> 5;
  const float* xin = (tm < 128) ? p.x_prompt : (p.x_sample - (size_t)NTP * 1024);
#pragma unroll
  for (int mi = 0; mi < 2; ++mi) {
#pragma unroll
    for (int i = 0; i < 16; ++i) {
      const size_t row = (size_t)(tm * 128 + wm * 64 + mi * 32 + crow(i, h));
      float ss = 0.f;
#pragma unroll
      for (int ni = 0; ni < 2; ++ni) {
        const int c = tn * 128 + wn * 64 + ni * 32 + r;
        const float hv = acc[mi][ni][i] + xin[row * 1024 + c];
        p.out[row * 1024 + c] = hv; ss += hv * hv;
      }
      ss += __shfl_xor(ss, 1); ss += __shfl_xor(ss, 2); ss += __shfl_xor(ss, 4); ss += __shfl_xor(ss, 8); ss += __shfl_xor(ss, 16);
      if (r == 0) ((float*)(p.ws + W_SS))[row * 16 + tn * 2 + wn] = ss;
    }
  }
}
constexpr int P6_TOTAL = NT / 4;
DI void final_norm_item(const Params& p, int it) {
  const int lane = threadIdx.x & 63, wave = threadIdx.x >> 6; const size_t row = (size_t)it * 4 + wave;
  const float* ssp = (const float*)(p.ws + W_SS) + row * 16;
  float ss = 0.f;
#pragma unroll
  for (int i = 0; i < 16; ++i) ss += ssp[i];
  const float rs = rsqrtf(ss * (1.f / 1024.f) + 1e-6f);
  float* o = p.out + row * 1024;
#pragma unroll
  for (int i = 0; i < 4; ++i) {
    float4 v = *(float4*)(o + (i * 64 + lane) * 4); const float4 gg = *(const float4*)(p.final_g + (i * 64 + lane) * 4);
    v.x *= rs * gg.x; v.y *= rs * gg.y; v.z *= rs * gg.z; v.w *= rs * gg.w;
    *(float4*)(o + (i * 64 + lane) * 4) = v;
  }
}


#define XB_TMO      128
#define XB_XCNT(j)  (256  + 64 * (j))
#define XB_XSUB(j)  (1280 + 64 * (j))
#define XB_XGEN(j)  (2304 + 64 * (j))
#define XB_TOP      3328
#define XB_TOPGEN   3392
#define XCD_BAR_WORDS 3456
#define XB_SPIN_CAP (1u << 18)
#define LAS __attribute__((address_space(3)))
DI unsigned xb_ld(unsigned* p)              { return __hip_atomic_load(p, __ATOMIC_RELAXED, __HIP_MEMORY_SCOPE_AGENT); }
DI unsigned xb_add(unsigned* p, unsigned v) { return __hip_atomic_fetch_add(p, v, __ATOMIC_RELAXED, __HIP_MEMORY_SCOPE_AGENT); }
DI unsigned xb_xcc_id() { return (unsigned)__builtin_amdgcn_s_getreg((3 << 11) | 20) & 0xFu; }
#define XB_SPIN(cond, bar) do { unsigned _sp = 0; while (cond) { __builtin_amdgcn_s_sleep(1); \
    if ((++_sp & 255u) == 0u) { if (xb_ld(&(bar)[XB_TMO])) break; if (_sp > XB_SPIN_CAP) { atomicAdd(&(bar)[XB_TMO], 1u); break; } } } } while (0)
struct XcdBarrier { unsigned* bar; unsigned x; volatile LAS unsigned* st; };
DI XcdBarrier xcd_barrier_post(unsigned* bar, volatile LAS unsigned* st) {
  XcdBarrier b; b.bar = bar; b.x = xb_xcc_id(); b.st = st;
  if (threadIdx.x == 0) (void)xb_add(&bar[XB_XCNT(b.x)], 1u);
  return b;
}
DI void xcd_barrier_complete(unsigned* bar, unsigned x, unsigned& nloc, unsigned& nx) {
  const unsigned G = gridDim.x * gridDim.y * gridDim.z;
  unsigned sum, cnt, mine, sp = 0u;
  for (;;) {
    sum = 0u; cnt = 0u; mine = 0u;
#pragma unroll
    for (unsigned j = 0; j < 16; ++j) { const unsigned c = xb_ld(&bar[XB_XCNT(j)]); sum += c; cnt += (c > 0u) ? 1u : 0u; mine = (j == x) ? c : mine; }
    if (sum == G) break;
    __builtin_amdgcn_s_sleep(1);
    if ((++sp & 255u) == 0u) { if (xb_ld(&bar[XB_TMO])) break; if (sp > XB_SPIN_CAP) { atomicAdd(&bar[XB_TMO], 1u); break; } }
  }
  nloc = mine > 0u ? mine : 1u; nx = cnt > 0u ? cnt : 1u;
}
DI void xcd_barrier(const XcdBarrier& b) {
  asm volatile("s_waitcnt vmcnt(0)" ::: "memory");
  __syncthreads();
  if (threadIdx.x == 0) {
    unsigned* bar = b.bar;
    __builtin_amdgcn_s_waitcnt(0);
    unsigned nloc = b.st[0], nx = b.st[1];
    if (nloc == 0u) { xcd_barrier_complete(bar, b.x, nloc, nx); b.st[0] = nloc; b.st[1] = nx; }
    const unsigned old = xb_add(&bar[XB_XSUB(b.x)], 1u);
    const unsigned gen = old / nloc;
    if (old + 1u == (gen + 1u) * nloc) {
      __builtin_amdgcn_fence(__ATOMIC_RELEASE, "agent");
      asm volatile("s_waitcnt vmcnt(0)" ::: "memory");
      const unsigned og = xb_add(&bar[XB_TOP], 1u);
      const unsigned tg = og / nx;
      if (og + 1u == (tg + 1u) * nx) xb_add(&bar[XB_TOPGEN], 1u);
      else XB_SPIN(xb_ld(&bar[XB_TOPGEN]) == tg, bar);
      __builtin_amdgcn_fence(__ATOMIC_ACQUIRE, "agent");
      xb_add(&bar[XB_XGEN(b.x)], 1u);
      asm volatile("s_waitcnt vmcnt(0)" ::: "memory");
    } else {
      XB_SPIN(xb_ld(&bar[XB_XGEN(b.x)]) == gen, bar);
      __builtin_amdgcn_fence(__ATOMIC_ACQUIRE, "agent");
      asm volatile("s_waitcnt vmcnt(0)" ::: "memory");
    }
  }
  __syncthreads();
}

constexpr int LDS_BYTES = 64 * 1024;

template <int PH>
DI void run_phase(const Params& p, char* lds) {
  if (PH == 0) { for (int it = blockIdx.x; it < P0_TOTAL; it += gridDim.x) phase0_item(p, it, lds); }
  if (PH == 1) { for (int it = blockIdx.x; it < P1_TOTAL; it += gridDim.x) phase1_item(p, it, lds); }
  if (PH == 2) { for (int it = blockIdx.x; it < P2_TOTAL; it += gridDim.x) phase2_item(p, it, lds); }
  if (PH == 7) { for (int it = blockIdx.x; it < H2_ITEMS; it += gridDim.x) hgrn_h2_item(p, it); }
  if (PH == 3) { for (int it = blockIdx.x; it < P3_TOTAL; it += gridDim.x) { if (it < P3_FIN) hgrn_h3_item(p, it); else prompt_attn_item(p, it - P3_FIN, lds); } }
  if (PH == 4) { for (int it = blockIdx.x; it < P4_TOTAL; it += gridDim.x) merge_a_tile(p, it, lds); }
  if (PH == 5) { for (int it = blockIdx.x; it < P5_TOTAL; it += gridDim.x) merge_b_tile(p, it, lds); }
  if (PH == 6) { for (int it = blockIdx.x; it < P6_TOTAL; it += gridDim.x) final_norm_item(p, it); }
}

__global__ void __launch_bounds__(256, 2) k_mega(Params p) {
  __shared__ __attribute__((aligned(16))) char lds[LDS_BYTES];
  volatile LAS unsigned* st = (volatile LAS unsigned*)(lds + LDS_BYTES - 16);
  if (threadIdx.x == 0) { st[0] = 0u; st[1] = 0u; }
  __syncthreads();
  const XcdBarrier bar = xcd_barrier_post((unsigned*)(p.ws + W_BAR), st);
  run_phase<0>(p, lds); xcd_barrier(bar);
  run_phase<1>(p, lds); xcd_barrier(bar);
  run_phase<2>(p, lds); xcd_barrier(bar);
  run_phase<7>(p, lds); xcd_barrier(bar);
  run_phase<3>(p, lds); xcd_barrier(bar);
  run_phase<4>(p, lds); xcd_barrier(bar);
  run_phase<5>(p, lds); xcd_barrier(bar);
  run_phase<6>(p, lds);
}

extern "C" void kernel_launch(void* const* d_in, const int* in_sizes, int n_in, void* d_out, int out_size,
                              void* d_ws, size_t ws_size, hipStream_t stream) {
  Params p{};
  p.x_prompt = (const float*)d_in[0]; p.x_sample = (const float*)d_in[1];
  p.cck = (const float*)d_in[2]; p.ccv = (const float*)d_in[3]; p.csk = (const float*)d_in[4]; p.csv = (const float*)d_in[5];
  p.swk = (const float*)d_in[6]; p.swv = (const float*)d_in[7]; p.shg = (const float*)d_in[8]; p.pt = (const int*)d_in[9];
  p.norm_g = (const float*)d_in[10]; p.w_in = (const float*)d_in[11];
  p.pos_k = (const float*)d_in[12]; p.w1_k = (const float*)d_in[13]; p.w2_k = (const float*)d_in[14];
  p.pos_v = (const float*)d_in[15]; p.w1_v = (const float*)d_in[16]; p.w2_v = (const float*)d_in[17];
  p.rel_bias = (const float*)d_in[18]; p.hg_lower = (const float*)d_in[19]; p.hg_norm_g = (const float*)d_in[20];
  p.w_ba = (const float*)d_in[21]; p.w_bb = (const float*)d_in[22]; p.w_out = (const float*)d_in[23]; p.final_g = (const float*)d_in[24];
  p.out = (float*)d_out; p.ws = (char*)d_ws;
  if ((size_t)out_size != O_END || ws_size < W_END) { fprintf(stderr, "kernel_launch: unexpected sizes out=%d ws=%zu (need %zu / %zu)\n", out_size, ws_size, (size_t)O_END, (size_t)W_END); return; }
  static int grid_blocks = 0;
  if (!grid_blocks) {
    int dev = 0, cus = 0, per_cu = 0;
    hipGetDevice(&dev);
    hipDeviceGetAttribute(&cus, hipDeviceAttributeMultiprocessorCount, dev);
    hipOccupancyMaxActiveBlocksPerMultiprocessor(&per_cu, k_mega, 256, 0);
    if (per_cu > 2) per_cu = 2;
    if (per_cu < 1) per_cu = 1;
    grid_blocks = cus * per_cu;
  }
  hipMemsetAsync((char*)d_ws + W_BAR, 0, XCD_BAR_WORDS * 4, stream);
  void* args[] = {&p};
  hipError_t e = hipLaunchCooperativeKernel((void*)k_mega, dim3(grid_blocks), dim3(256), args, 0, stream);
  if (e != hipSuccess) fprintf(stderr, "cooperative launch failed: %s (grid %d)\n", hipGetErrorString(e), grid_blocks);
}
```

Measured before the change: 1.577 ms.

## Restructure megakernel into 512-thread dual-half blocks with direct-to-LDS GEMM loads

Launches one 512-thread block per CU with 128 KB of dynamic LDS, split into two virtual 256-thread halves that each take work items. The GEMMs switch to global_load_lds double-buffered staging with swizzled LDS layouts, and the projection phase uses XCD-aware grouped tile scheduling for L2 reuse. Attention moves to the exp2 domain with LOG2E folded into the Q scale and the bias. It adds a fast no-mask tile path and skips rescaling when the running max does not change. Sample attention prefetches K blocks and V rows into registers and caches page-table entries in LDS; prompt attention items are halved, so each item now uses a full 512-thread block. The changes touch many interacting parts and carry correctness and occupancy risk.

New measurement: 1.390 ms. 1.13x faster.

```diff
diff --git a/kernel.hip b/kernel.hip
--- a/kernel.hip
+++ b/kernel.hip
@@ -85,9 +85,11 @@
 DI float bf2f(u16 v) { return __uint_as_float(((unsigned)v) << 16); }
 DI float bflo(unsigned v) { return __uint_as_float(v << 16); }
 DI float bfhi(unsigned v) { return __uint_as_float(v & 0xffff0000u); }
+constexpr float LOG2E = 1.4426950408889634f;
 DI float sigmoidf_(float x) { return 1.f / (1.f + __expf(-x)); }
 DI float siluf_(float x) { return x / (1.f + __expf(-x)); }
-DI int otid() { int t = threadIdx.x; asm volatile("" : "+v"(t)); return t; }
+DI int otid() { int t = threadIdx.x & 255; asm volatile("" : "+v"(t)); return t; }
+DI int otid512() { int t = threadIdx.x; asm volatile("" : "+v"(t)); return t; }
 DI int crow(int reg, int h) { return (reg & 3) + 8 * (reg >> 2) + 4 * h; }
 DI float wave_sum(float v) {
 #pragma unroll
@@ -112,7 +114,7 @@
 
 DI void transpose_tile(const float* __restrict__ src, int ldsrc, int K, int N, int k0, int n0,
                        u16* __restrict__ dst, int lddst, int dst_row_off, int dst_k0, int winperm, float* tl) {
-  const int tid = threadIdx.x;
+  const int tid = otid();
   __syncthreads();
   {
     const int n = tid & 63, kb = tid >> 6;
@@ -150,7 +152,7 @@
 constexpr int P0_TOTAL = P0_TR + P0_C1 + P0_NORM + P0_WCP + P0_PAD;
 
 DI void phase0_item(const Params& p, int it, char* lds) {
-  const int tid = threadIdx.x, lane = tid & 63, wave = tid >> 6;
+  const int tid = otid(), lane = tid & 63, wave = tid >> 6;
   float* tl = (float*)lds;
   if (it < P0_TR) {
     if (it < P0_WIN) {
@@ -271,6 +273,51 @@
     }
   }
 }
+
+typedef __attribute__((address_space(1))) const unsigned gptr_t;
+typedef __attribute__((address_space(3))) unsigned lptr_t;
+template <int NI>
+DI void gemm_glds(f32x16 (&acc)[2][NI], const u16* A, int lda, const u16* B, int ldb, int nkt, char* lds) {
+  const int tid = otid(), lane = tid & 63, wave = tid >> 6, wm = wave >> 1, wn = wave & 1;
+  const int r = lane & 31, h = lane >> 5;
+  const int lr = (wave << 3) + (lane >> 3);
+  const int lc = (lane & 7) ^ ((lane >> 3) & 7) ^ (wave & 1);
+  const u16* ga = A + (size_t)lr * lda + lc * 8;
+  const u16* gb = B + (size_t)lr * ldb + lc * 8;
+  const int sw = (lane & 7) ^ ((lane >> 3) & 1);
+  constexpr int STAGE = 16384 + 8192 * NI;
+#define GLDS_ISSUE(buf, kt_) do { \
+    char* sa_ = lds + (buf) * STAGE + tid * 16; \
+    _Pragma("unroll") for (int i_ = 0; i_ < 4; ++i_) \
+      __builtin_amdgcn_global_load_lds((gptr_t*)(ga + (size_t)(32 * i_) * lda + (kt_) * 64), (lptr_t*)(sa_ + i_ * 4096), 16, 0, 0); \
+    _Pragma("unroll") for (int i_ = 0; i_ < 2 * NI; ++i_) \
+      __builtin_amdgcn_global_load_lds((gptr_t*)(gb + (size_t)(32 * i_) * ldb + (kt_) * 64), (lptr_t*)(sa_ + 16384 + i_ * 4096), 16, 0, 0); \
+  } while (0)
+  __syncthreads();
+  GLDS_ISSUE(0, 0);
+#pragma unroll 1
+  for (int kt = 0; kt < nkt; ++kt) {
+    asm volatile("s_waitcnt vmcnt(0)" ::: "memory");
+    __syncthreads();
+    if (kt + 1 < nkt) GLDS_ISSUE((kt + 1) & 1, kt + 1);
+    const char* sA = lds + (kt & 1) * STAGE; const char* sB = sA + 16384;
+#pragma unroll
+    for (int s = 0; s < 4; ++s) {
+      const int co = ((2 * s + h) ^ sw) << 4;
+      bf16x8 a[2], bb[NI];
+#pragma unroll
+      for (int mi = 0; mi < 2; ++mi) a[mi] = *(const bf16x8*)(sA + (wm * 64 + mi * 32 + r) * 128 + co);
+#pragma unroll
+      for (int ni = 0; ni < NI; ++ni) bb[ni] = *(const bf16x8*)(sB + (wn * 32 * NI + ni * 32 + r) * 128 + co);
+#pragma unroll
+      for (int mi = 0; mi < 2; ++mi)
+#pragma unroll
+        for (int ni = 0; ni < NI; ++ni) acc[mi][ni] = MFMA32(a[mi], bb[ni], acc[mi][ni]);
+    }
+  }
+#undef GLDS_ISSUE
+  __syncthreads();
+}
 template <int NI>
 DI void zero_acc(f32x16 (&acc)[2][NI]) {
 #pragma unroll
@@ -286,13 +333,12 @@
 constexpr int P1_CMP = DEC_BATCH * 2 * 2;
 constexpr int P1_TOTAL = P1_CMP + P1_GEMM;
 
-DI void proj_tile(const Params& p, int tm, int tn, char* lds) {
+DI void proj_tile(const Params& p, int tm, int tn, char* lds, bool store_ok) {
   f32x16 acc[2][2]; zero_acc<2>(acc);
-  LoadBf16 al{(const u16*)(p.ws + W_XN) + (size_t)tm * 128 * 1024, 1024};
-  LoadBf16 bl{(const u16*)(p.ws + W_WINT) + (size_t)tn * 128 * 1024, 1024};
-  gemm_main<2>(acc, al, bl, 16, lds);
+  gemm_glds<2>(acc, (const u16*)(p.ws + W_XN) + (size_t)tm * 128 * 1024, 1024, (const u16*)(p.ws + W_WINT) + (size_t)tn * 128 * 1024, 1024, 16, lds);
   const int tid = otid(), lane = tid & 63, wave = tid >> 6, wm = wave >> 1, wn = wave & 1, r = lane & 31, h = lane >> 5;
   const bool samp = tm >= 128;
+  if (!store_ok) return;
 #pragma unroll
   for (int mi = 0; mi < 2; ++mi)
 #pragma unroll
@@ -302,7 +348,7 @@
       if (tn < 4) {
         u16* d = (u16*)(p.ws + W_Q) + tn * 128 + c;
 #pragma unroll
-        for (int i = 0; i < 16; ++i) d[(size_t)(row0 + crow(i, h)) * 512] = f2bf(acc[mi][ni][i] * 0.125f);
+        for (int i = 0; i < 16; ++i) d[(size_t)(row0 + crow(i, h)) * 512] = f2bf(acc[mi][ni][i] * (0.125f * LOG2E));
       } else if (tn < 10) {
         const int kvg = tn - 4;
         u16* d = (u16*)(p.ws + W_KV) + (size_t)kvg * NT * 128 + c;
@@ -444,7 +490,7 @@
   }
   it -= P1_CMP;
   const int tm = it / G1_NT, tn = it % G1_NT;
-  proj_tile(p, tm, tn, lds);
+  proj_tile(p, tm, tn, lds, true);
 }
 
 
@@ -607,7 +653,7 @@
 
 constexpr int H2_ITEMS = 8 * 4 * 128 * 32 / 256;
 DI void hgrn_h2_item(const Params& p, int it) {
-  const int gt = it * 256 + threadIdx.x, bh = gt >> 12, e = (gt >> 5) & 127, dq = gt & 31;
+  const int gt = it * 256 + otid(), bh = gt >> 12, e = (gt >> 5) & 127, dq = gt & 31;
   const float* dst = (const float*)(p.ws + W_DST); const float* dec = (const float*)(p.ws + W_DEC); u16* spt = (u16*)(p.ws + W_SPT);
   float4 s = make_float4(0.f, 0.f, 0.f, 0.f);
 #pragma unroll 4
@@ -659,17 +705,18 @@
   }
 }
 
+typedef __attribute__((address_space(3))) const float lds_cf;
 template <int NR>
 DI void sa_scores(const float* qrows_, const float4 (&kk)[16], float (&sc)[NR]) {
-  const float* qrows = qrows_; asm volatile("" : "+v"(qrows));
+  lds_cf* qrows = (lds_cf*)qrows_; asm volatile("" : "+v"(qrows));
 #pragma unroll
   for (int r = 0; r < NR; ++r) {
     float a0 = 0.f, a1 = 0.f;
 #pragma unroll
     for (int dq = 0; dq < 16; dq += 2) {
-      const float4 q0 = *(const float4*)(qrows + r * 64 + dq * 4), q1 = *(const float4*)(qrows + r * 64 + dq * 4 + 4);
-      a0 += q0.x * kk[dq].x + q0.y * kk[dq].y + q0.z * kk[dq].z + q0.w * kk[dq].w;
-      a1 += q1.x * kk[dq + 1].x + q1.y * kk[dq + 1].y + q1.z * kk[dq + 1].z + q1.w * kk[dq + 1].w;
+      const f32x4 q0 = *(const __attribute__((address_space(3))) f32x4*)(qrows + r * 64 + dq * 4), q1 = *(const __attribute__((address_space(3))) f32x4*)(qrows + r * 64 + dq * 4 + 4);
+      a0 += q0[0] * kk[dq].x + q0[1] * kk[dq].y + q0[2] * kk[dq].z + q0[3] * kk[dq].w;
+      a1 += q1[0] * kk[dq + 1].x + q1[1] * kk[dq + 1].y + q1[2] * kk[dq + 1].z + q1[3] * kk[dq + 1].w;
     }
     sc[r] = a0 + a1;
     asm volatile("" : "+v"(sc[r]) :: "memory");
@@ -685,7 +732,7 @@
   for (int k = sub; k < nk; k += 16) m = fmaxf(m, P[k * NR + row]);
   m = fmaxf(m, __shfl_xor(m, 1)); m = fmaxf(m, __shfl_xor(m, 2)); m = fmaxf(m, __shfl_xor(m, 4)); m = fmaxf(m, __shfl_xor(m, 8));
   float l = 0.f;
-  for (int k = sub; k < nk; k += 16) { const float sv = P[k * NR + row]; const float pv = (sv > -1.0e38f) ? __expf(sv - m) : 0.f; P[k * NR + row] = pv; l += pv; }
+  for (int k = sub; k < nk; k += 16) { const float sv = P[k * NR + row]; const float pv = (sv > -1.0e38f) ? __builtin_amdgcn_exp2f(sv - m) : 0.f; P[k * NR + row] = pv; l += pv; }
   l += __shfl_xor(l, 1); l += __shfl_xor(l, 2); l += __shfl_xor(l, 4); l += __shfl_xor(l, 8);
   const float inv = (l > 0.f) ? 1.f / l : 0.f;
   for (int k = sub; k < nk; k += 16) P[k * NR + row] *= inv;
@@ -700,10 +747,12 @@
   float* imp = ofin + 1024;
   int* sel = (int*)(imp + 4 * 33);
   float* btab = (float*)(sel + 32);
-  __syncthreads();
+  int* pts = (int*)(btab + 4 * 129);
+  __syncthreads();
+  if (tid < 16) pts[tid] = p.pt[b * 16 + tid];
   for (int i = tid; i < 1024; i += 256) { const int row = i >> 6, dd = i & 63, t = row >> 2, r = row & 3;
     qs[i] = bf2f(((const u16*)(p.ws + W_Q))[(size_t)(NTP + b * 4 + t) * 512 + (g * 4 + r) * 64 + dd]); }
-  for (int i = tid; i < 4 * 129; i += 256) { const int r = i / 129, rel = i % 129; const int bk = rel < 128 ? T5B[rel] : 31; btab[i] = p.rel_bias[bk * 8 + g * 4 + r]; }
+  for (int i = tid; i < 4 * 129; i += 256) { const int r = i / 129, rel = i % 129; const int bk = rel < 128 ? T5B[rel] : 31; btab[i] = p.rel_bias[bk * 8 + g * 4 + r] * LOG2E; }
   __syncthreads();
   const int seq = BATCH + b;
   const float* gate = (const float*)(p.ws + W_GATE) + (size_t)(NTP + b * 4) * 24;
@@ -728,10 +777,12 @@
 #pragma unroll
     for (int r = 0; r < 16; ++r) o[r] = 0.f;
     const u16* vc = (const u16*)(p.ws + W_VCMP) + (size_t)(seq * 2 + g) * 128 * 64 + lane;
-    const int n1 = (32 * w + 32 < 127) ? 32 * w + 32 : 127;
-#pragma unroll 8
-    for (int n = 32 * w; n < n1; ++n) {
-      const float v = bf2f(vc[(size_t)n * 64]);
+    float vv[32];
+#pragma unroll
+    for (int i = 0; i < 32; ++i) { const int n = 32 * w + i; vv[i] = (n < 127) ? bf2f(vc[(size_t)n * 64]) : 0.f; }
+#pragma unroll
+    for (int i = 0; i < 32; ++i) {
+      const int n = 32 * w + i; const float v = vv[i];
 #pragma unroll
       for (int r4 = 0; r4 < 4; ++r4) { const float4 p4 = *(const float4*)(Sc + n * 16 + 4 * r4); o[4 * r4] += p4.x * v; o[4 * r4 + 1] += p4.y * v; o[4 * r4 + 2] += p4.z * v; o[4 * r4 + 3] += p4.w * v; }
     }
@@ -760,18 +811,26 @@
     const int t = w; const int* sl = sel + t * 8;
     const float* fresh_k = p.out + O_SCK + 2 * (size_t)NTS * 128 + (size_t)(b * 4) * 128 + g * 64;
     const float* fresh_v = p.out + O_SCK + 3 * (size_t)NTS * 128 + (size_t)(b * 4) * 128 + g * 64;
+    float4 kk[16], kn[16];
+    { const int blk = sl[0]; const float* kbase; bool okk;
+      if (blk < 32) { kbase = p.csk + (((size_t)pts[blk >> 1] * 128 + (blk & 1) * 64) * 2 + g) * 64; okk = true; } else { kbase = fresh_k; okk = lane < 4; }
+      sa_load_f32(kbase + (size_t)(okk ? lane : 0) * 128, okk, kk); }
     for (int jj = 0; jj < 8; ++jj) {
       const int blk = sl[jj];
-      const float* kbase; bool okk;
-      if (blk < 32) { const int page = p.pt[b * 16 + (blk >> 1)]; kbase = p.csk + (((size_t)page * 128 + (blk & 1) * 64) * 2 + g) * 64; okk = true; }
-      else { kbase = fresh_k; okk = lane < 4; }
-      float4 kk[16]; sa_load_f32(kbase + (size_t)(okk ? lane : 0) * 128, okk, kk);
+      if (jj < 7) {
+        const int bn = sl[jj + 1]; const float* kbase; bool okn;
+        if (bn < 32) { kbase = p.csk + (((size_t)pts[bn >> 1] * 128 + (bn & 1) * 64) * 2 + g) * 64; okn = true; } else { kbase = fresh_k; okn = lane < 4; }
+        sa_load_f32(kbase + (size_t)(okn ? lane : 0) * 128, okn, kn);
+      }
+      const bool okk = (blk < 32) || (lane < 4);
       float sc[4]; sa_scores<4>(qs + 4 * t * 64, kk, sc);
       const int rel = PAST + t - (blk * 64 + lane);
       const bool ok = okk && rel >= 0;
       const int bi = rel < 0 ? 0 : (rel < 128 ? rel : 128);
       *(float4*)(P + (jj * 64 + lane) * 4) = make_float4(ok ? sc[0] + btab[bi] : -3.0e38f, ok ? sc[1] + btab[129 + bi] : -3.0e38f,
                                                         ok ? sc[2] + btab[258 + bi] : -3.0e38f, ok ? sc[3] + btab[387 + bi] : -3.0e38f);
+#pragma unroll
+      for (int i = 0; i < 16; ++i) kk[i] = kn[i];
     }
     __syncthreads();
     sa_softmax<4>(P, 512, lane >> 4, lane & 15);
@@ -780,13 +839,18 @@
     for (int jj = 0; jj < 8; ++jj) {
       const int blk = sl[jj];
       const float* vbase; int ns;
-      if (blk < 32) { const int page = p.pt[b * 16 + (blk >> 1)]; vbase = p.csv + (((size_t)page * 128 + (blk & 1) * 64) * 2 + g) * 64; ns = 64; }
+      if (blk < 32) { vbase = p.csv + (((size_t)pts[blk >> 1] * 128 + (blk & 1) * 64) * 2 + g) * 64; ns = 64; }
       else { vbase = fresh_v; ns = 4; }
-#pragma unroll 8
-      for (int s_ = 0; s_ < ns; ++s_) {
-        const float v = vbase[(size_t)s_ * 128 + lane];
-        const float4 p4 = *(const float4*)(P + (jj * 64 + s_) * 4);
-        o[0] += p4.x * v; o[1] += p4.y * v; o[2] += p4.z * v; o[3] += p4.w * v;
+#pragma unroll 1
+      for (int s0 = 0; s0 < ns; s0 += 32) {
+        float vv[32];
+#pragma unroll
+        for (int i = 0; i < 32; ++i) vv[i] = (s0 + i < ns) ? vbase[(size_t)(s0 + i) * 128 + lane] : 0.f;
+#pragma unroll
+        for (int i = 0; i < 32; ++i) {
+          const float4 p4 = *(const float4*)(P + (jj * 64 + s0 + i) * 4);
+          o[0] += p4.x * vv[i]; o[1] += p4.y * vv[i]; o[2] += p4.z * vv[i]; o[3] += p4.w * vv[i];
+        }
       }
     }
 #pragma unroll
@@ -817,11 +881,17 @@
 #pragma unroll
     for (int r = 0; r < 16; ++r) o[r] = 0.f;
     const float* vst = p.swv + (size_t)b * 512 * 128 + g * 64 + lane;
-#pragma unroll 4
-    for (int key = 129 * w; key < 129 * w + 129; ++key) {
-      const float v = (key < 512) ? vst[(size_t)key * 128] : fresh_v[(size_t)(key - 512) * 128 + lane];
-#pragma unroll
-      for (int r4 = 0; r4 < 4; ++r4) { const float4 p4 = *(const float4*)(Sc + key * 16 + 4 * r4); o[4 * r4] += p4.x * v; o[4 * r4 + 1] += p4.y * v; o[4 * r4 + 2] += p4.z * v; o[4 * r4 + 3] += p4.w * v; }
+#pragma unroll 1
+    for (int k0 = 129 * w; k0 < 129 * w + 129; k0 += 32) {
+      float vv[32];
+#pragma unroll
+      for (int i = 0; i < 32; ++i) { const int key = k0 + i; vv[i] = (key >= 129 * w + 129 || key >= 516) ? 0.f : ((key < 512) ? vst[(size_t)key * 128] : fresh_v[(size_t)(key - 512) * 128 + lane]); }
+#pragma unroll
+      for (int i = 0; i < 32; ++i) {
+        const int key = (k0 + i < 576) ? k0 + i : 575; const float v = (k0 + i < 129 * w + 129) ? vv[i] : 0.f;
+#pragma unroll
+        for (int r4 = 0; r4 < 4; ++r4) { const float4 p4 = *(const float4*)(Sc + key * 16 + 4 * r4); o[4 * r4] += p4.x * v; o[4 * r4 + 1] += p4.y * v; o[4 * r4 + 2] += p4.z * v; o[4 * r4 + 3] += p4.w * v; }
+      }
     }
 #pragma unroll
     for (int r = 0; r < 16; ++r) obuf[(w * 16 + r) * 64 + lane] = o[r];
@@ -865,8 +935,8 @@
   for (int i = 0; i < 16; ++i) x[i] = 0.f;
 }
 
-template <bool WIN>
-DI void attn_tile(const u16* Kt, const u16* Vt, const float* brel_r, const bf16x8 (&qf)[4], int qpos, int kpos0, bool lane_on,
+template <bool WIN, bool FAST>
+DI void attn_tile(const u16* Kt, const u16* Vt, const float* brel_r, float cfar, const bf16x8 (&qf)[4], int qpos, int kpos0, bool lane_on,
                   float& m_run, float& l_run, f32x16 (&oacc)[2], int ql, int hh) {
   f32x16 sacc[2];
 #pragma unroll
@@ -879,33 +949,52 @@
     }
   }
   float mt = -1.0e30f;
-#pragma unroll
-  for (int kt = 0; kt < 2; ++kt)
-#pragma unroll
-    for (int i = 0; i < 16; ++i) {
-      const int rel = qpos - (kpos0 + 32 * kt + crow(i, hh));
-      const bool ok = lane_on && rel >= 0 && (!WIN || rel < 512);
-      const float sv = sacc[kt][i] + brel_r[rel < 0 ? 0 : (rel < 128 ? rel : 128)];
-      sacc[kt][i] = ok ? sv : -1.0e30f;
-      mt = fmaxf(mt, sacc[kt][i]);
-    }
+  if (FAST) {
+#pragma unroll
+    for (int kt = 0; kt < 2; ++kt)
+#pragma unroll
+      for (int i = 0; i < 16; ++i) mt = fmaxf(mt, sacc[kt][i]);
+    mt = lane_on ? mt + cfar : -1.0e30f;
+  } else {
+#pragma unroll
+    for (int kt = 0; kt < 2; ++kt)
+#pragma unroll
+      for (int i = 0; i < 16; ++i) {
+        const int rel = qpos - (kpos0 + 32 * kt + crow(i, hh));
+        const bool ok = lane_on && rel >= 0 && (!WIN || rel < 512);
+        const float sv = sacc[kt][i] + brel_r[rel < 0 ? 0 : (rel < 128 ? rel : 128)];
+        sacc[kt][i] = ok ? sv : -1.0e30f;
+        mt = fmaxf(mt, sacc[kt][i]);
+      }
+  }
   mt = fmaxf(mt, __shfl_xor(mt, 32));
   const float mn = fmaxf(m_run, mt);
-  const float alpha = __expf(m_run - mn);
+  if (!__all(mn == m_run)) {
+    const float alpha = __builtin_amdgcn_exp2f(m_run - mn);
+    l_run *= alpha;
+#pragma unroll
+    for (int dt = 0; dt < 2; ++dt)
+#pragma unroll
+      for (int i = 0; i < 16; ++i) oacc[dt][i] *= alpha;
+  }
   m_run = mn;
   float ls = 0.f;
-#pragma unroll
-  for (int kt = 0; kt < 2; ++kt)
-#pragma unroll
-    for (int i = 0; i < 16; ++i) {
-      const float pv = (sacc[kt][i] > -1.0e29f) ? __expf(sacc[kt][i] - mn) : 0.f;
-      sacc[kt][i] = pv; ls += pv;
-    }
-  l_run = l_run * alpha + ls;
-#pragma unroll
-  for (int dt = 0; dt < 2; ++dt)
-#pragma unroll
-    for (int i = 0; i < 16; ++i) oacc[dt][i] *= alpha;
+  if (FAST) {
+    const float dsh = lane_on ? cfar - mn : -1.0e30f;
+#pragma unroll
+    for (int kt = 0; kt < 2; ++kt)
+#pragma unroll
+      for (int i = 0; i < 16; ++i) { const float pv = __builtin_amdgcn_exp2f(sacc[kt][i] + dsh); sacc[kt][i] = pv; ls += pv; }
+  } else {
+#pragma unroll
+    for (int kt = 0; kt < 2; ++kt)
+#pragma unroll
+      for (int i = 0; i < 16; ++i) {
+        const float pv = (sacc[kt][i] > -1.0e29f) ? __builtin_amdgcn_exp2f(sacc[kt][i] - mn) : 0.f;
+        sacc[kt][i] = pv; ls += pv;
+      }
+  }
+  l_run += ls;
 #pragma unroll
   for (int kt = 0; kt < 2; ++kt)
 #pragma unroll
@@ -921,10 +1010,9 @@
 }
 
 DI void attn_load_tile(u16* Kt, u16* Vt, const u16* ksrc  , const u16* vtsrc  ) {
-  const int tid = otid();
-#pragma unroll
-  for (int i = 0; i < 2; ++i) {
-    const int idx = tid + 256 * i, rw = idx >> 3, ch = idx & 7;
+  const int tid = otid512();
+  {
+    const int idx = tid, rw = idx >> 3, ch = idx & 7;
     *(uint4*)(Kt + rw * AKS + ch * 8) = *(const uint4*)(ksrc + (size_t)rw * 128 + ch * 8);
     const uint4 v = *(const uint4*)(vtsrc + (size_t)rw * 2048 + ch * 8);
     *(uint2*)(Vt + rw * AVS + ch * 8) = make_uint2(v.x, v.y);
@@ -933,9 +1021,9 @@
 }
 
 DI void prompt_attn_item(const Params& p, int it, char* lds) {
-  const int qt = (it < 512) ? (63 - (it & 63)) : (it & 63), g = (it >> 6) & 1, b = (it >> 7) & 7;
-  const int t0 = qt * 32;
-  const int tid = otid(), lane = tid & 63, w = tid >> 6, ql = lane & 31, hh = lane >> 5, tl = ql >> 2, r = ql & 3;
+  const int qt = (it < 256) ? (31 - (it & 31)) : (it & 31), g = (it >> 5) & 1, b = (it >> 6) & 3 | ((it >> 8) << 2);
+  const int t0 = qt * 64;
+  const int tid = otid512(), lane = tid & 63, w = tid >> 6, ql = lane & 31, hh = lane >> 5, tl = ql >> 2, r = ql & 3;
   const int qpos = t0 + 8 * w + tl, head = g * 4 + r;
   const size_t tok = (size_t)b * 2048 + qpos;
   u16* Kt = (u16*)lds;
@@ -944,18 +1032,19 @@
   unsigned* wmask = (unsigned*)(brel + 4 * 129);
   const u16* Qb = (const u16*)(p.ws + W_Q);
   __syncthreads();
-  for (int i = tid; i < 4 * 129; i += 256) { const int rr = i / 129, rel = i % 129; const int bk = rel < 128 ? T5B[rel] : 31; brel[i] = p.rel_bias[bk * 8 + g * 4 + rr]; }
+  for (int i = tid; i < 4 * 129; i += 512) { const int rr = i / 129, rel = i % 129; const int bk = rel < 128 ? T5B[rel] : 31; brel[i] = p.rel_bias[bk * 8 + g * 4 + rr] * LOG2E; }
   bf16x8 qf[4];
 #pragma unroll
   for (int ks = 0; ks < 4; ++ks) qf[ks] = *(const bf16x8*)(Qb + tok * 512 + head * 64 + 16 * ks + 8 * hh);
   const float* gt = (const float*)(p.ws + W_GATE) + tok * 24;
   const float* brel_r = brel + r * 129;
+  const float cfar = p.rel_bias[31 * 8 + head] * LOG2E;
   f32x16 of[2];
   unsigned selm;
   {
 #pragma unroll
-    for (int i = 0; i < 4; ++i) {
-      const int idx = tid + 256 * i;
+    for (int i = 0; i < 2; ++i) {
+      const int idx = tid + 512 * i;
       { const int n = idx >> 3, ch = idx & 7;
         *(uint4*)(Kt + n * AKS + ch * 8) = *(const uint4*)((const u16*)(p.ws + W_KCMP) + ((size_t)(b * 2 + g) * 128 + n) * 64 + ch * 8); }
       { const int dd = idx >> 4, ch = idx & 15;
@@ -990,7 +1079,7 @@
 #pragma unroll
     for (int kt = 0; kt < 4; ++kt)
 #pragma unroll
-      for (int i = 0; i < 16; ++i) { const float pv = (sacc[kt][i] > -1.0e29f) ? __expf(sacc[kt][i] - mt) : 0.f; sacc[kt][i] = pv; ls += pv; }
+      for (int i = 0; i < 16; ++i) { const float pv = (sacc[kt][i] > -1.0e29f) ? __builtin_amdgcn_exp2f(sacc[kt][i] - mt) : 0.f; sacc[kt][i] = pv; ls += pv; }
     ls += __shfl_xor(ls, 32);
     const float inv = ls > 0.f ? 1.f / ls : 0.f;
 #pragma unroll
@@ -1051,43 +1140,62 @@
     if (lane == 0) wmask[w] = um;
   }
   __syncthreads();
-  const unsigned un = wmask[0] | wmask[1] | wmask[2] | wmask[3];
+  const unsigned un = wmask[0] | wmask[1] | wmask[2] | wmask[3] | wmask[4] | wmask[5] | wmask[6] | wmask[7];
   {
-    float m_run = -1.0e30f, l_run = 0.f; f32x16 oacc[2]; zero16(oacc[0]); zero16(oacc[1]);
     const u16* ks = (const u16*)(p.ws + W_KV) + (size_t)2 * NT * 128 + (size_t)b * 2048 * 128 + g * 64;
-    const u16* vt = (const u16*)(p.ws + W_VST) + (size_t)(b * 2 + g) * 64 * 2048;
-    for (int j = 0; j < 32; ++j) {
-      if (!((un >> j) & 1u)) continue;
-      __syncthreads();
-      attn_load_tile(Kt, Vt, ks + (size_t)j * 64 * 128, vt + j * 64);
-      __syncthreads();
-      const bool on = (selm >> j) & 1u;
-      if (__ballot(on) != 0ull) attn_tile<false>(Kt, Vt, brel_r, qf, qpos, j * 64, on, m_run, l_run, oacc, ql, hh);
-    }
-    l_run += __shfl_xor(l_run, 32);
-    const float sc = gt[8 + head] * (l_run > 0.f ? 1.f / l_run : 0.f);
-#pragma unroll
-    for (int dt = 0; dt < 2; ++dt)
-#pragma unroll
-      for (int i = 0; i < 16; ++i) of[dt][i] += sc * oacc[dt][i];
-  }
-  {
-    float m_run = -1.0e30f, l_run = 0.f; f32x16 oacc[2]; zero16(oacc[0]); zero16(oacc[1]);
+    const u16* vts = (const u16*)(p.ws + W_VST) + (size_t)(b * 2 + g) * 64 * 2048;
     const u16* kw = (const u16*)(p.ws + W_KV) + (size_t)4 * NT * 128 + (size_t)b * 2048 * 128 + g * 64;
-    const u16* vt = (const u16*)(p.ws + W_VWT) + (size_t)(b * 2 + g) * 64 * 2048;
-    const int jlo = (t0 >= 511) ? ((t0 - 511) >> 6) : 0, jhi = (t0 + 31) >> 6;
-    for (int j = jlo; j <= jhi; ++j) {
-      __syncthreads();
-      attn_load_tile(Kt, Vt, kw + (size_t)j * 64 * 128, vt + j * 64);
-      __syncthreads();
-      attn_tile<true>(Kt, Vt, brel_r, qf, qpos, j * 64, true, m_run, l_run, oacc, ql, hh);
-    }
-    l_run += __shfl_xor(l_run, 32);
-    const float sc = gt[16 + head] * (l_run > 0.f ? 1.f / l_run : 0.f);
-#pragma unroll
-    for (int dt = 0; dt < 2; ++dt)
-#pragma unroll
-      for (int i = 0; i < 16; ++i) of[dt][i] += sc * oacc[dt][i];
+    const u16* vtw = (const u16*)(p.ws + W_VWT) + (size_t)(b * 2 + g) * 64 * 2048;
+    const int rw = tid >> 3, ch = tid & 7;
+    uint4 kreg, vreg;
+#define ATT_PREFETCH(kb, vb, j_) do { kreg = *(const uint4*)((kb) + ((size_t)(j_) * 64 + rw) * 128 + ch * 8); vreg = *(const uint4*)((vb) + (size_t)rw * 2048 + (j_) * 64 + ch * 8); } while (0)
+#define ATT_COMMIT() do { *(uint4*)(Kt + rw * AKS + ch * 8) = kreg; *(uint2*)(Vt + rw * AVS + ch * 8) = make_uint2(vreg.x, vreg.y); *(uint2*)(Vt + rw * AVS + ch * 8 + 4) = make_uint2(vreg.z, vreg.w); } while (0)
+    const int jlo = (t0 >= 511) ? ((t0 - 511) >> 6) : 0, jhi = (t0 + 63) >> 6;
+    {
+      float m_run = -1.0e30f, l_run = 0.f; f32x16 oacc[2]; zero16(oacc[0]); zero16(oacc[1]);
+      unsigned rem = un;
+      int j = __builtin_ctz(rem); rem &= rem - 1u;
+      ATT_PREFETCH(ks, vts, j);
+      for (;;) {
+        __syncthreads();
+        ATT_COMMIT();
+        __syncthreads();
+        const int jn = rem ? __builtin_ctz(rem) : -1;
+        if (jn >= 0) { rem &= rem - 1u; ATT_PREFETCH(ks, vts, jn); } else { ATT_PREFETCH(kw, vtw, jlo); }
+        const bool on = (selm >> j) & 1u;
+        if (__ballot(on) != 0ull) {
+          if (64 * j + 63 + 128 <= t0 + 8 * w) attn_tile<false, true>(Kt, Vt, brel_r, cfar, qf, qpos, j * 64, on, m_run, l_run, oacc, ql, hh);
+          else attn_tile<false, false>(Kt, Vt, brel_r, cfar, qf, qpos, j * 64, on, m_run, l_run, oacc, ql, hh);
+        }
+        if (jn < 0) break;
+        j = jn;
+      }
+      l_run += __shfl_xor(l_run, 32);
+      const float sc = gt[8 + head] * (l_run > 0.f ? 1.f / l_run : 0.f);
+#pragma unroll
+      for (int dt = 0; dt < 2; ++dt)
+#pragma unroll
+        for (int i = 0; i < 16; ++i) of[dt][i] += sc * oacc[dt][i];
+    }
+    {
+      float m_run = -1.0e30f, l_run = 0.f; f32x16 oacc[2]; zero16(oacc[0]); zero16(oacc[1]);
+      for (int j = jlo; j <= jhi; ++j) {
+        __syncthreads();
+        ATT_COMMIT();
+        __syncthreads();
+        if (j < jhi) ATT_PREFETCH(kw, vtw, j + 1);
+        if (64 * j + 63 + 128 <= t0 + 8 * w && 64 * j + 511 >= t0 + 8 * w + 7) attn_tile<true, true>(Kt, Vt, brel_r, cfar, qf, qpos, j * 64, true, m_run, l_run, oacc, ql, hh);
+        else attn_tile<true, false>(Kt, Vt, brel_r, cfar, qf, qpos, j * 64, true, m_run, l_run, oacc, ql, hh);
+      }
+      l_run += __shfl_xor(l_run, 32);
+      const float sc = gt[16 + head] * (l_run > 0.f ? 1.f / l_run : 0.f);
+#pragma unroll
+      for (int dt = 0; dt < 2; ++dt)
+#pragma unroll
+        for (int i = 0; i < 16; ++i) of[dt][i] += sc * oacc[dt][i];
+    }
+#undef ATT_PREFETCH
+#undef ATT_COMMIT
   }
   {
     const u16* za = (const u16*)(p.ws + W_ZA) + tok * 512 + head * 64; u16* oa = (u16*)(p.ws + W_OA) + tok * 512 + head * 64;
@@ -1103,16 +1211,16 @@
   }
 }
 constexpr int P3_FIN = BATCH * 4 * 32;
-constexpr int P3_ATT = BATCH * 2 * 64;
+constexpr int P3_ATT = BATCH * 2 * 32;
 constexpr int P3_TOTAL = P3_FIN + P3_ATT;
 
 constexpr int P4_TOTAL = G1_MT * 16;
 DI void merge_a_tile(const Params& p, int it, char* lds) {
   const int tm = it >> 4, tn = it & 15;
   f32x16 aa[2][1], ab[2][1]; zero_acc<1>(aa); zero_acc<1>(ab);
-  { LoadBf16 al{(const u16*)(p.ws + W_OA) + (size_t)tm * 128 * 512, 512}; LoadBf16 bl{(const u16*)(p.ws + W_WBAT) + (size_t)tn * 64 * 512, 512}; gemm_main<1>(aa, al, bl, 8, lds); }
-  { LoadBf16 al{(const u16*)(p.ws + W_OB) + (size_t)tm * 128 * 512, 512}; LoadBf16 bl{(const u16*)(p.ws + W_WBBT) + (size_t)tn * 64 * 512, 512}; gemm_main<1>(ab, al, bl, 8, lds); }
-  const int tid = threadIdx.x, lane = tid & 63, wave = tid >> 6, wm = wave >> 1, wn = wave & 1, r = lane & 31, h = lane >> 5;
+  gemm_glds<1>(aa, (const u16*)(p.ws + W_OA) + (size_t)tm * 128 * 512, 512, (const u16*)(p.ws + W_WBAT) + (size_t)tn * 64 * 512, 512, 8, lds);
+  gemm_glds<1>(ab, (const u16*)(p.ws + W_OB) + (size_t)tm * 128 * 512, 512, (const u16*)(p.ws + W_WBBT) + (size_t)tn * 64 * 512, 512, 8, lds);
+  const int tid = otid(), lane = tid & 63, wave = tid >> 6, wm = wave >> 1, wn = wave & 1, r = lane & 31, h = lane >> 5;
 #pragma unroll
   for (int mi = 0; mi < 2; ++mi) {
     const int c = tn * 64 + wn * 32 + r;
@@ -1128,9 +1236,8 @@
 DI void merge_b_tile(const Params& p, int it, char* lds) {
   const int tm = it >> 3, tn = it & 7;
   f32x16 acc[2][2]; zero_acc<2>(acc);
-  LoadBf16 al{(const u16*)(p.ws + W_Y) + (size_t)tm * 128 * 1024, 1024}; LoadBf16 bl{(const u16*)(p.ws + W_WOUTT) + (size_t)tn * 128 * 1024, 1024};
-  gemm_main<2>(acc, al, bl, 16, lds);
-  const int tid = threadIdx.x, lane = tid & 63, wave = tid >> 6, wm = wave >> 1, wn = wave & 1, r = lane & 31, h = lane >> 5;
+  gemm_glds<2>(acc, (const u16*)(p.ws + W_Y) + (size_t)tm * 128 * 1024, 1024, (const u16*)(p.ws + W_WOUTT) + (size_t)tn * 128 * 1024, 1024, 16, lds);
+  const int tid = otid(), lane = tid & 63, wave = tid >> 6, wm = wave >> 1, wn = wave & 1, r = lane & 31, h = lane >> 5;
   const float* xin = (tm < 128) ? p.x_prompt : (p.x_sample - (size_t)NTP * 1024);
 #pragma unroll
   for (int mi = 0; mi < 2; ++mi) {
@@ -1151,7 +1258,7 @@
 }
 constexpr int P6_TOTAL = NT / 4;
 DI void final_norm_item(const Params& p, int it) {
-  const int lane = threadIdx.x & 63, wave = threadIdx.x >> 6; const size_t row = (size_t)it * 4 + wave;
+  const int tid_ = otid(), lane = tid_ & 63, wave = tid_ >> 6; const size_t row = (size_t)it * 4 + wave;
   const float* ssp = (const float*)(p.ws + W_SS) + row * 16;
   float ss = 0.f;
 #pragma unroll
@@ -1181,9 +1288,9 @@
 DI unsigned xb_xcc_id() { return (unsigned)__builtin_amdgcn_s_getreg((3 << 11) | 20) & 0xFu; }
 #define XB_SPIN(cond, bar) do { unsigned _sp = 0; while (cond) { __builtin_amdgcn_s_sleep(1); \
     if ((++_sp & 255u) == 0u) { if (xb_ld(&(bar)[XB_TMO])) break; if (_sp > XB_SPIN_CAP) { atomicAdd(&(bar)[XB_TMO], 1u); break; } } } } while (0)
-struct XcdBarrier { unsigned* bar; unsigned x; volatile LAS unsigned* st; };
-DI XcdBarrier xcd_barrier_post(unsigned* bar, volatile LAS unsigned* st) {
-  XcdBarrier b; b.bar = bar; b.x = xb_xcc_id(); b.st = st;
+struct XcdBarrier { unsigned* bar; unsigned x; unsigned nloc, nx; };
+DI XcdBarrier xcd_barrier_post(unsigned* bar) {
+  XcdBarrier b; b.bar = bar; b.x = xb_xcc_id(); b.nloc = 0u; b.nx = 0u;
   if (threadIdx.x == 0) (void)xb_add(&bar[XB_XCNT(b.x)], 1u);
   return b;
 }
@@ -1200,14 +1307,14 @@
   }
   nloc = mine > 0u ? mine : 1u; nx = cnt > 0u ? cnt : 1u;
 }
-DI void xcd_barrier(const XcdBarrier& b) {
+DI void xcd_barrier(XcdBarrier& b) {
   asm volatile("s_waitcnt vmcnt(0)" ::: "memory");
   __syncthreads();
   if (threadIdx.x == 0) {
     unsigned* bar = b.bar;
     __builtin_amdgcn_s_waitcnt(0);
-    unsigned nloc = b.st[0], nx = b.st[1];
-    if (nloc == 0u) { xcd_barrier_complete(bar, b.x, nloc, nx); b.st[0] = nloc; b.st[1] = nx; }
+    unsigned nloc = b.nloc, nx = b.nx;
+    if (nloc == 0u) { xcd_barrier_complete(bar, b.x, nloc, nx); b.nloc = nloc; b.nx = nx; }
     const unsigned old = xb_add(&bar[XB_XSUB(b.x)], 1u);
     const unsigned gen = old / nloc;
     if (old + 1u == (gen + 1u) * nloc) {
@@ -1229,26 +1336,39 @@
   __syncthreads();
 }
 
-constexpr int LDS_BYTES = 64 * 1024;
 
 template <int PH>
-DI void run_phase(const Params& p, char* lds) {
-  if (PH == 0) { for (int it = blockIdx.x; it < P0_TOTAL; it += gridDim.x) phase0_item(p, it, lds); }
-  if (PH == 1) { for (int it = blockIdx.x; it < P1_TOTAL; it += gridDim.x) phase1_item(p, it, lds); }
-  if (PH == 2) { for (int it = blockIdx.x; it < P2_TOTAL; it += gridDim.x) phase2_item(p, it, lds); }
-  if (PH == 7) { for (int it = blockIdx.x; it < H2_ITEMS; it += gridDim.x) hgrn_h2_item(p, it); }
-  if (PH == 3) { for (int it = blockIdx.x; it < P3_TOTAL; it += gridDim.x) { if (it < P3_FIN) hgrn_h3_item(p, it); else prompt_attn_item(p, it - P3_FIN, lds); } }
-  if (PH == 4) { for (int it = blockIdx.x; it < P4_TOTAL; it += gridDim.x) merge_a_tile(p, it, lds); }
-  if (PH == 5) { for (int it = blockIdx.x; it < P5_TOTAL; it += gridDim.x) merge_b_tile(p, it, lds); }
-  if (PH == 6) { for (int it = blockIdx.x; it < P6_TOTAL; it += gridDim.x) final_norm_item(p, it); }
-}
-
-__global__ void __launch_bounds__(256, 2) k_mega(Params p) {
-  __shared__ __attribute__((aligned(16))) char lds[LDS_BYTES];
-  volatile LAS unsigned* st = (volatile LAS unsigned*)(lds + LDS_BYTES - 16);
-  if (threadIdx.x == 0) { st[0] = 0u; st[1] = 0u; }
-  __syncthreads();
-  const XcdBarrier bar = xcd_barrier_post((unsigned*)(p.ws + W_BAR), st);
+DI void run_phase(const Params& p, char* lds_all) {
+  const int half = __builtin_amdgcn_readfirstlane(threadIdx.x >> 8);
+  const int vb = blockIdx.x * 2 + half, nvb = gridDim.x * 2;
+  char* lds = lds_all + half * 65536;
+  if (PH == 0) { for (int it = vb; it < P0_TOTAL; it += nvb) phase0_item(p, it, lds); }
+  if (PH == 1) {
+    for (int it = vb; it < P1_CMP; it += nvb) phase1_item(p, it, lds);
+    const int x = blockIdx.x & 7, nli = (gridDim.x >> 3) * 2;
+    constexpr int NSN = (G1_NT + 7) / 8, NS = ((G1_MT + 7) / 8) * NSN;
+    for (int S = x; S < NS; S += 8)
+      for (int li = (blockIdx.x >> 3) * 2 + half; li < 64; li += nli) {
+        const int tm = (S / NSN) * 8 + (li & 7), tn = (S % NSN) * 8 + (li >> 3);
+        const bool ok = tm < G1_MT && tn < G1_NT;
+        proj_tile(p, ok ? tm : 0, ok ? tn : 0, lds, ok);
+      }
+  }
+  if (PH == 2) { for (int it = vb; it < P2_TOTAL; it += nvb) phase2_item(p, it, lds); }
+  if (PH == 7) { for (int it = vb; it < H2_ITEMS; it += nvb) hgrn_h2_item(p, it); }
+  if (PH == 3) {
+    for (int it = vb; it < P3_FIN; it += nvb) hgrn_h3_item(p, it);
+    for (int it = blockIdx.x; it < P3_ATT; it += gridDim.x) prompt_attn_item(p, it, lds_all);
+  }
+  if (PH == 4) { for (int it = vb; it < P4_TOTAL; it += nvb) merge_a_tile(p, it, lds); }
+  if (PH == 5) { for (int it = vb; it < P5_TOTAL; it += nvb) merge_b_tile(p, it, lds); }
+  if (PH == 6) { for (int it = vb; it < P6_TOTAL; it += nvb) final_norm_item(p, it); }
+}
+
+constexpr int LDS_DYN = 128 * 1024;
+__global__ void __launch_bounds__(512, 2) k_mega(Params p) {
+  extern __shared__ __attribute__((aligned(16))) char lds[];
+  XcdBarrier bar = xcd_barrier_post((unsigned*)(p.ws + W_BAR));
   run_phase<0>(p, lds); xcd_barrier(bar);
   run_phase<1>(p, lds); xcd_barrier(bar);
   run_phase<2>(p, lds); xcd_barrier(bar);
@@ -1277,13 +1397,13 @@
     int dev = 0, cus = 0, per_cu = 0;
     hipGetDevice(&dev);
     hipDeviceGetAttribute(&cus, hipDeviceAttributeMultiprocessorCount, dev);
-    hipOccupancyMaxActiveBlocksPerMultiprocessor(&per_cu, k_mega, 256, 0);
-    if (per_cu > 2) per_cu = 2;
-    if (per_cu < 1) per_cu = 1;
-    grid_blocks = cus * per_cu;
+    hipFuncSetAttribute((const void*)k_mega, hipFuncAttributeMaxDynamicSharedMemorySize, LDS_DYN);
+    hipOccupancyMaxActiveBlocksPerMultiprocessor(&per_cu, k_mega, 512, LDS_DYN);
+    if (per_cu < 1) fprintf(stderr, "kernel_launch: occupancy query reports %d blocks per CU\n", per_cu);
+    grid_blocks = cus;
   }
   hipMemsetAsync((char*)d_ws + W_BAR, 0, XCD_BAR_WORDS * 4, stream);
   void* args[] = {&p};
-  hipError_t e = hipLaunchCooperativeKernel((void*)k_mega, dim3(grid_blocks), dim3(256), args, 0, stream);
+  hipError_t e = hipLaunchCooperativeKernel((void*)k_mega, dim3(grid_blocks), dim3(512), args, LDS_DYN, stream);
   if (e != hipSuccess) fprintf(stderr, "cooperative launch failed: %s (grid %d)\n", hipGetErrorString(e), grid_blocks);
 }
```
